# Kernel optimization log

Measured on AMD Instinct MI355X. Metric: run time of the kernel, lower is better.

## Reference

```python
"""Hybrid bidirectional encoder layer (DEPTH layers) applied to two request batches with shared weights.

Inputs:  x_prompt (BATCH, SEQ, D_MODEL), x_sample (DEC_BATCH, DEC_SEQ, D_MODEL), parameters.
Outputs: (y_prompt (BATCH, SEQ, D_MODEL), y_sample (DEC_BATCH, DEC_SEQ, D_MODEL)).

Per layer:
  x = x + 1/2 SwiGLU_1(RMSNorm(x))                                  (macaron half-step FFN)
  h = RMSNorm(x); P = h @ W_in  -> [gMLP u|v, diff-attn q|k|v, branch gates]
  A = chunked spatial gating  u * (W_s RMSNorm(v) + b)  over 128-token chunks, 8 channel groups
  B = differential attention (QK-norm, T5 relative bias, learned lambda, per-head RMSNorm)
  x = x + W_o( sigmoid(g_a) * A W_pa + sigmoid(g_b) * B W_pb )
  x = x + 1/2 SwiGLU_2(RMSNorm(x))
  x = RMSNorm(x)                                                     (Conformer block-final norm)
"""
import math
import jax
import jax.numpy as jnp
from jax import lax

D_MODEL = 1024
BATCH = 16
SEQ = 2048
DEPTH = 1
DEC_BATCH = 4
DEC_SEQ = 4096

D_FF = 2816
CHUNK = 128
A_WIDTH = 512
A_GROUPS = 8
A_GROUP_DIM = A_WIDTH // A_GROUPS
B_HEADS = 4
HEAD_DIM = 64
B_QK = B_HEADS * 2 * HEAD_DIM
B_V = B_HEADS * 2 * HEAD_DIM
Q_BLOCK = 128
N_BUCKETS = 32
MAX_DISTANCE = 128
IN_COLS = 2 * A_WIDTH + 2 * B_QK + B_V + 2 * D_MODEL
EPS = 1e-6


def rms_norm(x, g):
    xf = x.astype(jnp.float32)
    y = xf * lax.rsqrt(jnp.mean(xf * xf, axis=-1, keepdims=True) + EPS)
    return (y * g.astype(jnp.float32)).astype(x.dtype)


def swiglu_ffn(x, w_in, w_out):
    gate, up = jnp.split(x @ w_in, 2, axis=-1)
    return (jax.nn.silu(gate) * up) @ w_out


def rel_position_bucket(rel):
    half = N_BUCKETS // 2
    max_exact = half // 2
    bucket = jnp.where(rel > 0, half, 0).astype(jnp.int32)
    n = jnp.abs(rel)
    nf = jnp.maximum(n, 1).astype(jnp.float32)
    large = max_exact + (jnp.log(nf / max_exact) / math.log(MAX_DISTANCE / max_exact)
                         * (half - max_exact)).astype(jnp.int32)
    large = jnp.minimum(large, half - 1)
    return bucket + jnp.where(n < max_exact, n, large)


def spatial_gating(u, v, norm_g, w_s, b_s):
    B, S, _ = v.shape
    vc = rms_norm(v, norm_g).reshape(B, S // CHUNK, CHUNK, A_GROUPS, A_GROUP_DIM)
    s = jnp.einsum('gts,bcsgd->bctgd', w_s, vc) + b_s.T[None, None, :, :, None]
    return u * s.reshape(B, S, A_WIDTH)


def diff_attention(q, k, v, lam, rel_bias):
    B, S, H, _, dh = q.shape
    nq = S // Q_BLOCK
    qb = jnp.moveaxis(q.reshape(B, nq, Q_BLOCK, H, 2, dh), 1, 0)
    kpos = jnp.arange(S, dtype=jnp.int32)

    def one_block(args):
        qblk, start = args
        logits = jnp.einsum('bqhcd,bkhcd->bhcqk', qblk, k,
                            preferred_element_type=jnp.float32)
        qpos = start + jnp.arange(Q_BLOCK, dtype=jnp.int32)
        bias = rel_bias[rel_position_bucket(kpos[None, :] - qpos[:, None])].astype(jnp.float32)
        logits = logits + jnp.transpose(bias, (2, 0, 1))[None, :, None]
        p = jax.nn.softmax(logits, axis=-1)
        w = p[:, :, 0] - lam * p[:, :, 1]
        return jnp.einsum('bhqk,bkhe->bqhe', w.astype(v.dtype), v)

    starts = jnp.arange(nq, dtype=jnp.int32) * Q_BLOCK
    out = lax.map(one_block, (qb, starts))
    return jnp.moveaxis(out, 0, 1).reshape(B, S, H, 2 * dh)


def encoder_layer(x, layer_idx, rel_bias, ffn1_norm, ffn1_w_in, ffn1_w_out, mix_norm, w_in,
                  gate_bias, sgu_norm, sgu_w, sgu_b, q_norm, k_norm, lambda_q1, lambda_k1,
                  lambda_q2, lambda_k2, diff_subln, w_proj_a, w_proj_b, w_out,
                  ffn2_norm, ffn2_w_in, ffn2_w_out, final_norm):
    B, S, _ = x.shape
    x = x + 0.5 * swiglu_ffn(rms_norm(x, ffn1_norm), ffn1_w_in, ffn1_w_out)

    h = rms_norm(x, mix_norm)
    proj = h @ w_in
    c0 = 2 * A_WIDTH
    c1 = c0 + B_QK
    c2 = c1 + B_QK
    c3 = c2 + B_V
    uv, q, k, v, g = jnp.split(proj, [c0, c1, c2, c3], axis=-1)

    u, va = jnp.split(jax.nn.gelu(uv), 2, axis=-1)
    a_out = spatial_gating(u, va, sgu_norm, sgu_w, sgu_b)

    q = rms_norm(q.reshape(B, S, B_HEADS, 2, HEAD_DIM), q_norm) * (HEAD_DIM ** -0.5)
    k = rms_norm(k.reshape(B, S, B_HEADS, 2, HEAD_DIM), k_norm)
    v = v.reshape(B, S, B_HEADS, 2 * HEAD_DIM)
    lambda_init = 0.8 - 0.6 * math.exp(-0.3 * layer_idx)
    lam = (jnp.exp(jnp.sum(lambda_q1.astype(jnp.float32) * lambda_k1.astype(jnp.float32)))
           - jnp.exp(jnp.sum(lambda_q2.astype(jnp.float32) * lambda_k2.astype(jnp.float32)))
           + lambda_init)
    b_out = diff_attention(q, k, v, lam, rel_bias)
    b_out = (rms_norm(b_out, diff_subln) * (1.0 - lambda_init)).reshape(B, S, B_V)

    gates = jax.nn.sigmoid((g + gate_bias).astype(jnp.float32)).astype(x.dtype)
    g_a, g_b = jnp.split(gates, 2, axis=-1)
    merged = g_a * (a_out @ w_proj_a) + g_b * (b_out @ w_proj_b)
    x = x + merged @ w_out

    x = x + 0.5 * swiglu_ffn(rms_norm(x, ffn2_norm), ffn2_w_in, ffn2_w_out)
    return rms_norm(x, final_norm)


def setup_inputs(seed: int = 0) -> dict:
    key = jax.random.key(seed)
    ks = iter(jax.random.split(key, 40))
    nrm = lambda shape, s: jax.random.normal(next(ks), shape, jnp.float32) * s
    gain = lambda shape: 1.0 + nrm(shape, 0.01)
    L = DEPTH
    return {
        "x_prompt": nrm((BATCH, SEQ, D_MODEL), 1.0),
        "x_sample": nrm((DEC_BATCH, DEC_SEQ, D_MODEL), 1.0),
        "rel_bias": nrm((N_BUCKETS, B_HEADS), 0.5),
        "ffn1_norm": gain((L, D_MODEL)),
        "ffn1_w_in": nrm((L, D_MODEL, 2 * D_FF), D_MODEL ** -0.5),
        "ffn1_w_out": nrm((L, D_FF, D_MODEL), D_FF ** -0.5),
        "mix_norm": gain((L, D_MODEL)),
        "w_in": nrm((L, D_MODEL, IN_COLS), D_MODEL ** -0.5),
        "gate_bias": nrm((L, 2 * D_MODEL), 0.02),
        "sgu_norm": gain((L, A_WIDTH)),
        "sgu_w": nrm((L, A_GROUPS, CHUNK, CHUNK), CHUNK ** -0.5),
        "sgu_b": 1.0 + nrm((L, A_GROUPS, CHUNK), 0.02),
        "q_norm": gain((L, HEAD_DIM)),
        "k_norm": gain((L, HEAD_DIM)),
        "lambda_q1": nrm((L, HEAD_DIM), 0.1),
        "lambda_k1": nrm((L, HEAD_DIM), 0.1),
        "lambda_q2": nrm((L, HEAD_DIM), 0.1),
        "lambda_k2": nrm((L, HEAD_DIM), 0.1),
        "diff_subln": gain((L, 2 * HEAD_DIM)),
        "w_proj_a": nrm((L, A_WIDTH, D_MODEL), A_WIDTH ** -0.5),
        "w_proj_b": nrm((L, B_V, D_MODEL), B_V ** -0.5),
        "w_out": nrm((L, D_MODEL, D_MODEL), D_MODEL ** -0.5),
        "ffn2_norm": gain((L, D_MODEL)),
        "ffn2_w_in": nrm((L, D_MODEL, 2 * D_FF), D_MODEL ** -0.5),
        "ffn2_w_out": nrm((L, D_FF, D_MODEL), D_FF ** -0.5),
        "final_norm": gain((L, D_MODEL)),
    }


def reference(x_prompt, x_sample, rel_bias, ffn1_norm, ffn1_w_in, ffn1_w_out, mix_norm, w_in,
              gate_bias, sgu_norm, sgu_w, sgu_b, q_norm, k_norm, lambda_q1, lambda_k1,
              lambda_q2, lambda_k2, diff_subln, w_proj_a, w_proj_b, w_out,
              ffn2_norm, ffn2_w_in, ffn2_w_out, final_norm):
    y_prompt = x_prompt
    y_sample = x_sample
    for l in range(DEPTH):
        layer_params = (ffn1_norm[l], ffn1_w_in[l], ffn1_w_out[l], mix_norm[l], w_in[l],
                        gate_bias[l], sgu_norm[l], sgu_w[l], sgu_b[l], q_norm[l], k_norm[l],
                        lambda_q1[l], lambda_k1[l], lambda_q2[l], lambda_k2[l], diff_subln[l],
                        w_proj_a[l], w_proj_b[l], w_out[l], ffn2_norm[l], ffn2_w_in[l],
                        ffn2_w_out[l], final_norm[l])
        y_prompt = encoder_layer(y_prompt, l, rel_bias, *layer_params)
        y_sample = encoder_layer(y_sample, l, rel_bias, *layer_params)
    return (y_prompt, y_sample)
```

## Files before the change

kernel.hip:

```cpp
#include <hip/hip_runtime.h>
#include <hip/hip_cooperative_groups.h>
#include <cstdio>
#include <cstdint>
namespace cg = cooperative_groups;

#define LAS __attribute__((address_space(3)))
typedef unsigned short bf16_t;
typedef short bf16x8 __attribute__((ext_vector_type(8)));
typedef short s16x4 __attribute__((ext_vector_type(4)));
typedef float f32x4 __attribute__((ext_vector_type(4)));
typedef float f32x2 __attribute__((ext_vector_type(2)));
typedef unsigned u32x4 __attribute__((ext_vector_type(4)));
typedef unsigned u32x2 __attribute__((ext_vector_type(2)));
typedef __bf16 bf16x2_t __attribute__((ext_vector_type(2)));

constexpr int DM = 1024, DFF = 2816, MP = 32768, MS = 16384, MT = MP + MS;
constexpr int NSEQ_P = 16, SEQ_P = 2048, NSEQ_S = 4, SEQ_S = 4096;
constexpr int NA1 = 2560, NG = 2048, NIN = NA1 + NG;
constexpr float EPS = 1e-6f;
constexpr float LOG2E = 1.4426950408889634f;
constexpr float QSCALE = 0.125f * LOG2E;

constexpr size_t MiB = 1u << 20;
constexpr size_t WS_STA = 0, WS_STV = 3 * MiB;
constexpr size_t WS_W1IN = 6 * MiB;
constexpr size_t WS_W1OUT = WS_W1IN + (size_t)5632 * 1024 * 2;
constexpr size_t WS_WIN = WS_W1OUT + (size_t)1024 * 2816 * 2;
constexpr size_t WS_WP = WS_WIN + (size_t)4608 * 1024 * 2;
constexpr size_t WS_WO = WS_WP + (size_t)1024 * 1024 * 2;
constexpr size_t WS_W2IN = WS_WO + (size_t)1024 * 1024 * 2;
constexpr size_t WS_W2OUT = WS_W2IN + (size_t)5632 * 1024 * 2;
constexpr size_t WS_SGUW = WS_W2OUT + (size_t)1024 * 2816 * 2;
constexpr size_t WS_R = 53 * MiB;
static_assert(WS_SGUW + 8 * 128 * 128 * 2 <= WS_R, "weights fit");
constexpr size_t WS_XB = WS_R;
constexpr size_t WS_MG = WS_R;
constexpr size_t WS_UQ = WS_R + 96 * MiB;
constexpr size_t WS_XB2 = WS_UQ;
constexpr size_t WS_VA = WS_R + 192 * MiB;
constexpr size_t WS_KB = WS_R + 240 * MiB;
constexpr size_t WS_VB = WS_R + 288 * MiB;
constexpr size_t WS_GA = WS_R + 192 * MiB;
constexpr size_t WS_GB = WS_R + 288 * MiB;
constexpr size_t WS_ACT = WS_R + 192 * MiB;
constexpr size_t WS_END = WS_ACT + (size_t)MT * DFF * 2;
static_assert(WS_END <= 512 * MiB, "workspace");

constexpr int LDS_BYTES = 147456;

__device__ __forceinline__ unsigned cvtpk(float lo, float hi) { f32x2 v = {lo, hi}; bf16x2_t b = __builtin_convertvector(v, bf16x2_t); return __builtin_bit_cast(unsigned, b); }
__device__ __forceinline__ float bflo(unsigned w) { return __uint_as_float(w << 16); }
__device__ __forceinline__ float bfhi(unsigned w) { return __uint_as_float(w & 0xffff0000u); }
__device__ __forceinline__ float fast_rcp(float x) { return __builtin_amdgcn_rcpf(x); }
__device__ __forceinline__ float fast_exp2(float x) { return __builtin_amdgcn_exp2f(x); }
__device__ __forceinline__ float sigmoidf_(float x) { return fast_rcp(1.0f + fast_exp2(-LOG2E * x)); }
__device__ __forceinline__ float siluf_(float x) { return x * sigmoidf_(x); }
__device__ __forceinline__ float gelu_tanh(float x) { const float z = x + 0.044715f * x * x * x; return x * fast_rcp(1.0f + fast_exp2((-2.0f * 0.7978845608028654f * LOG2E) * z)); }
__device__ __forceinline__ float wave_sum(float v) {
#pragma unroll
    for (int o = 1; o < 64; o <<= 1) v += __shfl_xor(v, o);
    return v;
}
__device__ __forceinline__ float rstd_from(const float* st, int row, int np, float inv_dim) {
    float s = 0.f;
    if (np == 1) s = st[(size_t)row * 16];
    else { const f32x4* p = (const f32x4*)(st + (size_t)row * 16);
#pragma unroll 4
        for (int i = 0; i < np / 4; ++i) { const f32x4 v = p[i]; s += (v[0] + v[1]) + (v[2] + v[3]); } }
    return __builtin_amdgcn_rsqf(s * inv_dim + EPS);
}

namespace pg8 {
constexpr int BM = 256, BK = 64, HALF = 128, HTB = HALF * BK * 2, STAGE_BYTES = 8 * HTB, NXCD = 8, WGM = 8;
__host__ __device__ __forceinline__ int lds_byte(int r, int c) { const int st = (r >> 4) * 2 + (c >> 5), rr = r & 15, cc = c & 31, ob = rr * 64 + cc * 2; return st * 1024 + (ob ^ (((ob >> 9) & 1) << 5)); }
__host__ __device__ __forceinline__ void stage_rc(int b, int& R, int& C) { const int st = b / 1024, sb = b % 1024, swz = sb ^ (((sb >> 9) & 1) << 5); R = (st >> 1) * 16 + swz / 64; C = (st & 1) * 32 + (swz % 64) / 2; }
__host__ __device__ __forceinline__ int perm32(int rho) { const int n = rho >> 4, i = rho & 15; return 8 * (i >> 2) + 4 * n + (i & 3); }

struct Unit { int pm, pn; };
struct Gemm { const bf16_t* A; const bf16_t* Bt; int M, N, K; };

struct StaticOrder {
    int nM, nN, nwg, G, c;
    __device__ void init(int M, int N, int G_, int c_) { nM = M / BM; nN = N / BM; nwg = nM * nN; G = G_; c = c_; }
    __device__ bool next(int i, Unit& u) const {
        const long L = (long)i * G + c; if (L >= nwg) return false;
        int wgid = (int)L; { const int q = nwg / NXCD, r = nwg % NXCD, xcd = wgid % NXCD, off = wgid / NXCD; wgid = (xcd < r ? xcd * (q + 1) : r * (q + 1) + (xcd - r) * q) + off; }
        const int nig = WGM * nN, gid = wgid / nig, fm = gid * WGM, gsz = (nM - fm) < WGM ? (nM - fm) : WGM;
        u.pm = fm + ((wgid % nig) % gsz); u.pn = (wgid % nig) / gsz; return true;
    }
};

template <class Epi>
__device__ __forceinline__ void gemm_phase(LAS unsigned char* lds, const Gemm g, const StaticOrder& S, const Epi& E) {
    const int tid = threadIdx.x, wid = __builtin_amdgcn_readfirstlane(tid >> 6), lane = tid & 63, wr = wid >> 2, wc = wid & 3, fr = lane & 15, fq = lane >> 4;
    const int K = g.K, nt = K / BK;
    unsigned voffA[2], voffB[2];
#pragma unroll
    for (int i = 0; i < 2; ++i) { int R, C; stage_rc(tid * 16 + i * 8192, R, C); const int Rb = (R & ~31) + perm32(R & 31);
        voffA[i] = (unsigned)(R * K + C) * 2u; voffB[i] = (unsigned)(Rb * K + C) * 2u; }
    const size_t kstep = (size_t)(BK * 2);
    const size_t hstep = (size_t)HALF * K * 2;
    const size_t tstep = 2 * hstep;
    const unsigned ldsw = (unsigned)wid * 1024u;
    const int aoff = lds_byte(wr * 64 + fr, fq * 8), boff = lds_byte(wc * 32 + fr, fq * 8);
#define PG8_SA(b, h) (((b) * 2 + (h)) * HTB)
#define PG8_SB(b, h) ((4 + (b) * 2 + (h)) * HTB)
#define PG8_STAGE(bufoff, gbase, voff) do { _Pragma("unroll") for (int _i = 0; _i < 2; ++_i) \
        __builtin_amdgcn_global_load_lds((const unsigned*)((const char*)(gbase) + (voff)[_i]), (LAS unsigned*)(lds + (bufoff) + ldsw + _i * 8192), 16, 0, 0); } while (0)
#define PG8_LDA(dst, b, h) do { _Pragma("unroll") for (int m = 0; m < 4; ++m) _Pragma("unroll") for (int k = 0; k < 2; ++k) dst[m][k] = *(const LAS bf16x8*)(lds + PG8_SA(b, h) + aoff + m * 2048 + k * 1024); } while (0)
#define PG8_LDB(dst, b, h) do { _Pragma("unroll") for (int n = 0; n < 2; ++n) _Pragma("unroll") for (int k = 0; k < 2; ++k) dst[n][k] = *(const LAS bf16x8*)(lds + PG8_SB(b, h) + boff + n * 2048 + k * 1024); } while (0)
#define PG8_MMA(ai, bj, At, Bt) do { __builtin_amdgcn_s_setprio(1); _Pragma("unroll") for (int m = 0; m < 4; ++m) _Pragma("unroll") for (int n = 0; n < 2; ++n) _Pragma("unroll") for (int k = 0; k < 2; ++k) \
        acc[ai][bj][m][n] = __builtin_amdgcn_mfma_f32_16x16x32_bf16(Bt[n][k], At[m][k], acc[ai][bj][m][n], 0, 0, 0); __builtin_amdgcn_s_setprio(0); } while (0)
#define PG8_WAIT_V(n) asm volatile("s_waitcnt vmcnt(" #n ")" ::: "memory")
#define PG8_WAIT_L(n) asm volatile("s_waitcnt lgkmcnt(" #n ")" ::: "memory")
#define PG8_BAR __builtin_amdgcn_s_barrier()
#define PG8_SCHED __builtin_amdgcn_sched_barrier(0)
    Unit cur, nxt; int ui = 0;
    if (!S.next(0, cur)) return;
    f32x4 acc[2][2][4][2];
#pragma unroll
    for (int a = 0; a < 2; ++a)
#pragma unroll
        for (int b = 0; b < 2; ++b)
#pragma unroll
            for (int m = 0; m < 4; ++m)
#pragma unroll
                for (int n = 0; n < 2; ++n) acc[a][b][m][n] = (f32x4){0.f, 0.f, 0.f, 0.f};
    bf16x8 At[4][2], B0[2][2], B1[2][2];
    const char* cA = (const char*)g.A + (size_t)cur.pm * tstep; const char* cB = (const char*)g.Bt + (size_t)cur.pn * tstep;
    PG8_STAGE(PG8_SB(0, 0), cB, voffB); PG8_STAGE(PG8_SB(0, 1), cB + hstep, voffB); PG8_STAGE(PG8_SA(0, 0), cA, voffA); PG8_STAGE(PG8_SA(0, 1), cA + hstep, voffA);
    if (wr == 1) PG8_BAR;
    PG8_WAIT_V(2); PG8_BAR;
    PG8_STAGE(PG8_SB(1, 0), cB + kstep, voffB); PG8_STAGE(PG8_SA(1, 0), cA + kstep, voffA); PG8_STAGE(PG8_SB(1, 1), cB + hstep + kstep, voffB);
    PG8_WAIT_V(6); PG8_BAR;
    for (;;) {
        const bool has_next = S.next(ui + 1, nxt);
        const char* nA = has_next ? (const char*)g.A + (size_t)nxt.pm * tstep : cA; const char* nB = has_next ? (const char*)g.Bt + (size_t)nxt.pn * tstep : cB;
        for (int t = 0; t < nt; t += 2) {
            const bool last = (t == nt - 2);
            const char* a1 = cA + (size_t)(t + 1) * kstep;
            const char* a2 = last ? nA : cA + (size_t)(t + 2) * kstep; const char* b2 = last ? nB : cB + (size_t)(t + 2) * kstep;
            const char* a3 = a2 + kstep; const char* b3 = b2 + kstep;
            if constexpr (Epi::MIDK > 0) { if (t == Epi::MIDK) E.mid(acc, cur, wr, wc, fr, fq); }
            PG8_LDB(B0, 0, 0); PG8_LDB(B1, 0, 1); PG8_SCHED; PG8_LDA(At, 0, 0); PG8_STAGE(PG8_SA(1, 1), a1 + hstep, voffA);
            PG8_WAIT_V(8); PG8_WAIT_L(0); PG8_BAR; PG8_MMA(0, 0, At, B0); PG8_MMA(0, 1, At, B1); PG8_BAR; PG8_SCHED;
            PG8_LDA(At, 0, 1); PG8_STAGE(PG8_SB(0, 0), b2, voffB); PG8_STAGE(PG8_SB(0, 1), b2 + hstep, voffB); PG8_STAGE(PG8_SA(0, 0), a2, voffA);
            PG8_WAIT_V(8); PG8_WAIT_L(0); PG8_BAR; PG8_MMA(1, 0, At, B0); PG8_MMA(1, 1, At, B1); PG8_BAR; PG8_SCHED;
            PG8_LDB(B0, 1, 0); PG8_LDB(B1, 1, 1); PG8_SCHED; PG8_LDA(At, 1, 0); PG8_STAGE(PG8_SA(0, 1), a2 + hstep, voffA);
            PG8_WAIT_V(8); PG8_WAIT_L(0); PG8_BAR; PG8_MMA(0, 0, At, B0); PG8_MMA(0, 1, At, B1); PG8_BAR; PG8_SCHED;
            PG8_LDA(At, 1, 1); PG8_STAGE(PG8_SB(1, 0), b3, voffB); PG8_STAGE(PG8_SB(1, 1), b3 + hstep, voffB); PG8_STAGE(PG8_SA(1, 0), a3, voffA);
            PG8_WAIT_V(8); PG8_WAIT_L(0); PG8_BAR; PG8_MMA(1, 0, At, B0); PG8_MMA(1, 1, At, B1); PG8_BAR; PG8_SCHED;
        }
        if (wr == 0) PG8_BAR;
        E(acc, cur, wr, wc, fr, fq);
        if (!has_next) break;
#pragma unroll
        for (int a = 0; a < 2; ++a)
#pragma unroll
            for (int b = 0; b < 2; ++b)
#pragma unroll
                for (int m = 0; m < 4; ++m)
#pragma unroll
                    for (int n = 0; n < 2; ++n) acc[a][b][m][n] = (f32x4){0.f, 0.f, 0.f, 0.f};
        cur = nxt; cA = nA; cB = nB; ++ui;
        if (wr == 1) PG8_BAR;
    }
    PG8_WAIT_V(0);
    PG8_BAR;
#undef PG8_SA
#undef PG8_SB
#undef PG8_STAGE
#undef PG8_LDA
#undef PG8_LDB
#undef PG8_MMA
#undef PG8_WAIT_V
#undef PG8_WAIT_L
#undef PG8_BAR
#undef PG8_SCHED
}
}
using pg8::Unit;
typedef f32x4 Acc[2][2][4][2];
#define FENCE() asm volatile("" ::: "memory")

struct EpiSwiGLU {
    static constexpr int MIDK = 0;
    bf16_t* O; const float* st; int np;
    __device__ __forceinline__ void mid(Acc&, const Unit&, int, int, int, int) const {}
    __device__ __forceinline__ void operator()(const Acc& acc, const Unit& u, int wr, int wc, int fr, int fq) const {
        const int col = u.pn * 128 + wc * 32 + fq * 8;
#pragma unroll
        for (int ai = 0; ai < 2; ++ai)
#pragma unroll
            for (int m = 0; m < 4; ++m) {
                const int r = u.pm * 256 + ai * 128 + wr * 64 + m * 16 + fr;
                const float rs = rstd_from(st, r, np, 1.0f / 1024.0f);
                float o[8];
#pragma unroll
                for (int n = 0; n < 2; ++n)
#pragma unroll
                    for (int e = 0; e < 4; ++e) { const float gv = acc[ai][0][m][n][e] * rs, uv = acc[ai][1][m][n][e] * rs; o[4 * n + e] = siluf_(gv) * uv; }
                u32x4 w; w.x = cvtpk(o[0], o[1]); w.y = cvtpk(o[2], o[3]); w.z = cvtpk(o[4], o[5]); w.w = cvtpk(o[6], o[7]);
                *(u32x4*)(O + (size_t)r * DFF + col) = w;
            }
    }
};

struct EpiRes {
    static constexpr int MIDK = 0;
    const float* baseA; const float* baseB; float* out; bf16_t* xb; float* st; float scale;
    __device__ __forceinline__ void mid(Acc&, const Unit&, int, int, int, int) const {}
    __device__ __forceinline__ void operator()(const Acc& acc, const Unit& u, int wr, int wc, int fr, int fq) const {
        const int col = u.pn * 256 + wc * 32 + fq * 8;
#pragma unroll
        for (int ai = 0; ai < 2; ++ai)
#pragma unroll
            for (int m = 0; m < 4; ++m) {
                const int r = u.pm * 256 + ai * 128 + wr * 64 + m * 16 + fr;
                const float* bp = (r < MP ? baseA : baseB) + (size_t)r * DM + col;
                float q = 0.f;
#pragma unroll
                for (int bj = 0; bj < 2; ++bj) {
                    const f32x4 b0 = *(const f32x4*)(bp + bj * 128), b1 = *(const f32x4*)(bp + bj * 128 + 4);
                    const f32x4 v0 = b0 + acc[ai][bj][m][0] * scale, v1 = b1 + acc[ai][bj][m][1] * scale;
                    float* op = out + (size_t)r * DM + col + bj * 128;
                    *(f32x4*)op = v0; *(f32x4*)(op + 4) = v1;
                    q += (v0[0] * v0[0] + v0[1] * v0[1]) + (v0[2] * v0[2] + v0[3] * v0[3]) + (v1[0] * v1[0] + v1[1] * v1[1]) + (v1[2] * v1[2] + v1[3] * v1[3]);
                    if (xb) { u32x4 w; w.x = cvtpk(v0[0], v0[1]); w.y = cvtpk(v0[2], v0[3]); w.z = cvtpk(v1[0], v1[1]); w.w = cvtpk(v1[2], v1[3]);
                        *(u32x4*)(xb + (size_t)r * DM + col + bj * 128) = w; }
                }
                q += __shfl_xor(q, 16); q += __shfl_xor(q, 32);
                if (fq == 0) st[(size_t)r * 16 + u.pn * 4 + wc] = q;
                if (m & 1) FENCE();
            }
    }
};

struct EpiMixA {
    static constexpr int MIDK = 0;
    bf16_t* UQ; bf16_t* VA; bf16_t* KB; bf16_t* VB; const float* st; float* stv; const float* qn; const float* kn;
    __device__ __forceinline__ void mid(Acc&, const Unit&, int, int, int, int) const {}
    __device__ __forceinline__ void operator()(const Acc& acc, const Unit& u, int wr, int wc, int fr, int fq) const {
        const int t = u.pn;
        if (t < 4 || t >= 8) {
            bf16_t* base; int pitch, c0; const bool act = t < 4;
            if (t < 2) { base = UQ; pitch = DM; c0 = 256 * t; } else if (t < 4) { base = VA; pitch = 512; c0 = 256 * (t - 2); } else { base = VB; pitch = 512; c0 = 256 * (t - 8); }
            const int col = c0 + wc * 32 + fq * 8;
#pragma unroll
            for (int ai = 0; ai < 2; ++ai)
#pragma unroll
                for (int m = 0; m < 4; ++m) {
                    const int r = u.pm * 256 + ai * 128 + wr * 64 + m * 16 + fr;
                    const float rs = rstd_from(st, r, 16, 1.0f / 1024.0f);
                    float q = 0.f;
#pragma unroll
                    for (int bj = 0; bj < 2; ++bj) {
                        float o[8];
#pragma unroll
                        for (int n = 0; n < 2; ++n)
#pragma unroll
                            for (int e = 0; e < 4; ++e) { float v = acc[ai][bj][m][n][e] * rs; if (act) v = gelu_tanh(v); o[4 * n + e] = v; q += v * v; }
                        u32x4 w; w.x = cvtpk(o[0], o[1]); w.y = cvtpk(o[2], o[3]); w.z = cvtpk(o[4], o[5]); w.w = cvtpk(o[6], o[7]);
                        *(u32x4*)(base + (size_t)r * pitch + col + bj * 128) = w;
                    }
                    if (t == 2 || t == 3) { q += __shfl_xor(q, 16); q += __shfl_xor(q, 32); if (fq == 0) stv[(size_t)r * 16 + (t - 2) * 4 + wc] = q; }
                }
        } else {
            const bool isq = t < 6;
            const float* gn = isq ? qn : kn; const float sc = isq ? QSCALE : 1.0f;
            f32x4 gv[2][2];
#pragma unroll
            for (int bj = 0; bj < 2; ++bj)
#pragma unroll
                for (int n = 0; n < 2; ++n) gv[bj][n] = *(const f32x4*)(gn + 32 * bj + 8 * fq + 4 * n) * sc;
            bf16_t* base = isq ? (UQ + 512 + 256 * (t - 4)) : (KB + 256 * (t - 6));
            const int pitch = isq ? DM : 512;
            const int col = wc * 64 + fq * 8;
#pragma unroll
            for (int ai = 0; ai < 2; ++ai)
#pragma unroll
                for (int m = 0; m < 4; ++m) {
                    const int r = u.pm * 256 + ai * 128 + wr * 64 + m * 16 + fr;
                    const float rs = rstd_from(st, r, 16, 1.0f / 1024.0f);
                    f32x4 v[2][2]; float q = 0.f;
#pragma unroll
                    for (int bj = 0; bj < 2; ++bj)
#pragma unroll
                        for (int n = 0; n < 2; ++n) { v[bj][n] = acc[ai][bj][m][n] * rs; const f32x4 x = v[bj][n]; q += (x[0] * x[0] + x[1] * x[1]) + (x[2] * x[2] + x[3] * x[3]); }
                    q += __shfl_xor(q, 16); q += __shfl_xor(q, 32);
                    const float rq = __builtin_amdgcn_rsqf(q * (1.0f / 64.0f) + EPS);
#pragma unroll
                    for (int bj = 0; bj < 2; ++bj) {
                        const f32x4 a = v[bj][0] * gv[bj][0] * rq, b = v[bj][1] * gv[bj][1] * rq;
                        u32x4 w; w.x = cvtpk(a[0], a[1]); w.y = cvtpk(a[2], a[3]); w.z = cvtpk(b[0], b[1]); w.w = cvtpk(b[2], b[3]);
                        *(u32x4*)(base + (size_t)r * pitch + col + bj * 32) = w;
                    }
                }
        }
    }
};

struct EpiGate {
    static constexpr int MIDK = 0;
    bf16_t* GA; bf16_t* GB; const float* st; const float* gbias;
    __device__ __forceinline__ void mid(Acc&, const Unit&, int, int, int, int) const {}
    __device__ __forceinline__ void operator()(const Acc& acc, const Unit& u, int wr, int wc, int fr, int fq) const {
        bf16_t* base = u.pn < 4 ? GA : GB; const int col = (u.pn & 3) * 256 + wc * 32 + fq * 8;
        const float* bp = gbias + u.pn * 256 + wc * 32 + fq * 8;
        f32x4 bv[2][2];
#pragma unroll
        for (int bj = 0; bj < 2; ++bj)
#pragma unroll
            for (int n = 0; n < 2; ++n) bv[bj][n] = *(const f32x4*)(bp + bj * 128 + 4 * n);
#pragma unroll
        for (int ai = 0; ai < 2; ++ai)
#pragma unroll
            for (int m = 0; m < 4; ++m) {
                const int r = u.pm * 256 + ai * 128 + wr * 64 + m * 16 + fr;
                const float rs = rstd_from(st, r, 16, 1.0f / 1024.0f);
#pragma unroll
                for (int bj = 0; bj < 2; ++bj) {
                    float o[8];
#pragma unroll
                    for (int n = 0; n < 2; ++n)
#pragma unroll
                        for (int e = 0; e < 4; ++e) o[4 * n + e] = sigmoidf_(acc[ai][bj][m][n][e] * rs + bv[bj][n][e]);
                    u32x4 w; w.x = cvtpk(o[0], o[1]); w.y = cvtpk(o[2], o[3]); w.z = cvtpk(o[4], o[5]); w.w = cvtpk(o[6], o[7]);
                    *(u32x4*)(base + (size_t)r * DM + col + bj * 128) = w;
                }
            }
    }
};

struct EpiMerge {
    static constexpr int MIDK = 8;
    const bf16_t* GA; const bf16_t* GB; bf16_t* MG;
    __device__ __forceinline__ void mid(Acc& acc, const Unit& u, int wr, int wc, int fr, int fq) const {
        int col = u.pn * 256 + wc * 32 + fq * 8, rb = u.pm * 256 + wr * 64 + fr;
        asm volatile("" : "+v"(col), "+v"(rb));
#pragma unroll
        for (int ai = 0; ai < 2; ++ai)
#pragma unroll
            for (int m = 0; m < 4; ++m) {
                const int r = rb + ai * 128 + m * 16;
#pragma unroll
                for (int bj = 0; bj < 2; ++bj) {
                    const u32x4 a = *(const u32x4*)(GA + (size_t)r * DM + col + bj * 128), b = *(const u32x4*)(GB + (size_t)r * DM + col + bj * 128);
                    f32x4 r0, r1;
                    r0[0] = bflo(a.x) * fast_rcp(bflo(b.x)); r0[1] = bfhi(a.x) * fast_rcp(bfhi(b.x)); r0[2] = bflo(a.y) * fast_rcp(bflo(b.y)); r0[3] = bfhi(a.y) * fast_rcp(bfhi(b.y));
                    r1[0] = bflo(a.z) * fast_rcp(bflo(b.z)); r1[1] = bfhi(a.z) * fast_rcp(bfhi(b.z)); r1[2] = bflo(a.w) * fast_rcp(bflo(b.w)); r1[3] = bfhi(a.w) * fast_rcp(bfhi(b.w));
                    acc[ai][bj][m][0] *= r0; acc[ai][bj][m][1] *= r1;
                }
                if (m & 1) FENCE();
            }
    }
    __device__ __forceinline__ void operator()(const Acc& acc, const Unit& u, int wr, int wc, int fr, int fq) const {
        const int col = u.pn * 256 + wc * 32 + fq * 8;
#pragma unroll
        for (int ai = 0; ai < 2; ++ai)
#pragma unroll
            for (int m = 0; m < 4; ++m) {
                const int r = u.pm * 256 + ai * 128 + wr * 64 + m * 16 + fr;
#pragma unroll
                for (int bj = 0; bj < 2; ++bj) {
                    const u32x4 b = *(const u32x4*)(GB + (size_t)r * DM + col + bj * 128);
                    const f32x4 v0 = acc[ai][bj][m][0], v1 = acc[ai][bj][m][1];
                    u32x4 w; w.x = cvtpk(v0[0] * bflo(b.x), v0[1] * bfhi(b.x)); w.y = cvtpk(v0[2] * bflo(b.y), v0[3] * bfhi(b.y));
                    w.z = cvtpk(v1[0] * bflo(b.z), v1[1] * bfhi(b.z)); w.w = cvtpk(v1[2] * bflo(b.w), v1[3] * bfhi(b.w));
                    *(u32x4*)(MG + (size_t)r * DM + col + bj * 128) = w;
                }
                if (m & 1) FENCE();
            }
    }
};

struct Params { const float* in[26]; float* out; unsigned char* ws; int ph_lo, ph_hi; };

__device__ __forceinline__ void transpose_item(const float* W, int ldw, int k0, int srccol0, const float* gain, bf16_t* dst, int dpitch, int drow0, int dk0, LAS float* scr, int lane) {
#pragma unroll 8
    for (int i = 0; i < 32; ++i) { const int kk = 2 * i + (lane >> 5); float v = W[(size_t)(k0 + kk) * ldw + srccol0 + (lane & 31)]; if (gain) v *= gain[k0 + kk]; scr[kk * 33 + (lane & 31)] = v; }
    asm volatile("s_waitcnt lgkmcnt(0)" ::: "memory");
    const int c = lane & 7;
#pragma unroll
    for (int j = 0; j < 4; ++j) { const int n = (lane >> 3) + 8 * j; const LAS float* s = scr + (8 * c) * 33 + n;
        u32x4 o; o.x = cvtpk(s[0 * 33], s[1 * 33]); o.y = cvtpk(s[2 * 33], s[3 * 33]); o.z = cvtpk(s[4 * 33], s[5 * 33]); o.w = cvtpk(s[6 * 33], s[7 * 33]);
        *(u32x4*)(dst + (size_t)(drow0 + n) * dpitch + dk0 + k0 + 8 * c) = o; }
    asm volatile("s_waitcnt lgkmcnt(0)" ::: "memory");
}
__device__ __forceinline__ int map_ffn_in(int n) { const int pn = n >> 8, p = n & 255; return p < 128 ? 128 * pn + p : DFF + 128 * pn + (p - 128); }
__device__ __forceinline__ int map_win(int n) { if (n < 1024 || n >= 2048) return n; const int pn = n >> 8, p = n & 255, bj = p >> 7, wc = (p & 127) >> 5, j = p & 31; return 256 * pn + 64 * wc + 32 * bj + j; }

__device__ __forceinline__ void prologue(const Params& P, LAS unsigned char* lds, int gw, int NGW, int wave, int lane) {
    unsigned char* ws = P.ws;
    LAS float* scr = (LAS float*)(lds + wave * 16384);
    constexpr int I_IN = 16 * 176, I_OUT = 44 * 32, I_WIN = 16 * 144, I_P = 8 * 32, I_O = 16 * 32;
    constexpr int NITEMS = 2 * I_IN + 2 * I_OUT + I_WIN + 2 * I_P + I_O;
    for (int it = gw; it < NITEMS; it += NGW) {
        int r = it;
        if (r < 2 * I_IN) { const int w = r / I_IN; r -= w * I_IN; const int kb = r / 176, nb = r % 176;
            transpose_item(P.in[w ? 23 : 4], 2 * DFF, 64 * kb, map_ffn_in(32 * nb), P.in[w ? 22 : 3], (bf16_t*)(ws + (w ? WS_W2IN : WS_W1IN)), 1024, 32 * nb, 0, scr, lane); continue; }
        r -= 2 * I_IN;
        if (r < 2 * I_OUT) { const int w = r / I_OUT; r -= w * I_OUT; const int kb = r / 32, nb = r % 32;
            transpose_item(P.in[w ? 24 : 5], DM, 64 * kb, 32 * nb, nullptr, (bf16_t*)(ws + (w ? WS_W2OUT : WS_W1OUT)), DFF, 32 * nb, 0, scr, lane); continue; }
        r -= 2 * I_OUT;
        if (r < I_WIN) { const int kb = r / 144, nb = r % 144;
            transpose_item(P.in[7], NIN, 64 * kb, map_win(32 * nb), P.in[6], (bf16_t*)(ws + WS_WIN), 1024, 32 * nb, 0, scr, lane); continue; }
        r -= I_WIN;
        if (r < 2 * I_P) { const int w = r / I_P; r -= w * I_P; const int kb = r / 32, nb = r % 32;
            transpose_item(P.in[w ? 20 : 19], DM, 64 * kb, 32 * nb, nullptr, (bf16_t*)(ws + WS_WP), 1024, 32 * nb, w ? 512 : 0, scr, lane); continue; }
        r -= 2 * I_P;
        { const int kb = r / 32, nb = r % 32; transpose_item(P.in[21], DM, 64 * kb, 32 * nb, nullptr, (bf16_t*)(ws + WS_WO), 1024, 32 * nb, 0, scr, lane); }
    }
    { bf16_t* d = (bf16_t*)(ws + WS_SGUW); const float* s = P.in[10];
      for (int i = gw * 64 + lane; i < 8 * 128 * 128; i += NGW * 64) { const int lo = i & 31, hi = i & ~31, f = lo >> 3, e = lo & 7; const int src = hi + (e < 4 ? 4 * f + e : 16 + 4 * f + e - 4);
          const unsigned w = cvtpk(s[src], 0.f); d[i] = (bf16_t)(w & 0xffffu); } }
    { bf16_t* xb = (bf16_t*)(ws + WS_XB); float* st = (float*)(ws + WS_STA);
      for (int m = gw; m < MT; m += NGW) {
          const float* xr = (m < MP ? P.in[0] + (size_t)m * DM : P.in[1] + (size_t)(m - MP) * DM);
          const f32x4* x4 = (const f32x4*)xr + lane; f32x4 v[4]; float s = 0.f;
#pragma unroll
          for (int j = 0; j < 4; ++j) { v[j] = x4[64 * j]; s += (v[j][0] * v[j][0] + v[j][1] * v[j][1]) + (v[j][2] * v[j][2] + v[j][3] * v[j][3]); }
          s = wave_sum(s);
          u32x2* o = (u32x2*)(xb + (size_t)m * DM) + lane;
#pragma unroll
          for (int j = 0; j < 4; ++j) { u32x2 w; w.x = cvtpk(v[j][0], v[j][1]); w.y = cvtpk(v[j][2], v[j][3]); o[64 * j] = w; }
          if (lane == 0) st[(size_t)m * 16] = s;
      } }
}

constexpr int AT_KP = 272, AT_VP = 288;
constexpr int AT_KB = 64 * AT_KP, AT_VB = 64 * AT_VP;
constexpr int AT_K0 = 0, AT_V0 = 2 * AT_KB, AT_TAB = AT_V0 + 2 * AT_VB;
static_assert(AT_TAB + 260 * 4 <= 131072, "attention LDS");

__device__ __forceinline__ s16x4 tr_read(const LAS unsigned char* p) { return __builtin_bit_cast(s16x4, __builtin_amdgcn_ds_read_tr16_b64_v4i16((LAS s16x4*)p)); }

__device__ __forceinline__ int t5_bucket(int rel) {
    int b = rel > 0 ? 16 : 0; const int n = rel < 0 ? -rel : rel;
    if (n < 8) return b + n;
    const float nf = (float)n;
    int large = 8 + (int)(logf(nf / 8.0f) / 2.772588722239781f * 8.0f);
    large = large < 15 ? large : 15;
    return b + large;
}

__device__ __forceinline__ void attn_unit(LAS unsigned char* lds, int seq, int h, int qb, bf16_t* UQ, const bf16_t* KB, const bf16_t* VB, const float* rel_bias, const float* subln, float lam, float bmax) {
    const int tid = threadIdx.x, lane = tid & 63, w = __builtin_amdgcn_readfirstlane(tid >> 6), r16 = lane & 15, fq = lane >> 4;
    int row0, S; if (seq < NSEQ_P) { row0 = seq * SEQ_P; S = SEQ_P; } else { row0 = MP + (seq - NSEQ_P) * SEQ_S; S = SEQ_S; }
    const int q0 = qb * 128, NT = S / 64;
    LAS float* tab = (LAS float*)(lds + AT_TAB);
    if (tid < 257) tab[tid] = LOG2E * (rel_bias[t5_bucket(tid - 128) * 4 + h] - bmax);
    bf16x8 qf[2][2];
    { const bf16_t* qp = UQ + (size_t)(row0 + q0 + 16 * w + r16) * DM + 512 + 128 * h + 8 * fq;
#pragma unroll
      for (int c = 0; c < 2; ++c)
#pragma unroll
          for (int kk = 0; kk < 2; ++kk) qf[c][kk] = *(const bf16x8*)(qp + 64 * c + 32 * kk); }
    f32x4 o[2][8];
#pragma unroll
    for (int c = 0; c < 2; ++c)
#pragma unroll
        for (int d = 0; d < 8; ++d) o[c][d] = (f32x4){0.f, 0.f, 0.f, 0.f};
    float l0 = 0.f, l1 = 0.f;
    const int skey = tid >> 4, sch = tid & 15;
    const bf16_t* kg = KB + (size_t)(row0 + skey) * 512 + 128 * h + 8 * sch;
    const bf16_t* vg = VB + (size_t)(row0 + skey) * 512 + 128 * h + 8 * sch;
    const int kdst = skey * AT_KP + sch * 16, vdst = skey * AT_VP + sch * 16;
    u32x4 kr[2], vr[2];
#pragma unroll
    for (int i = 0; i < 2; ++i) { kr[i] = *(const u32x4*)(kg + (size_t)i * 32 * 512); vr[i] = *(const u32x4*)(vg + (size_t)i * 32 * 512); }
#pragma unroll
    for (int i = 0; i < 2; ++i) { *(LAS u32x4*)(lds + AT_K0 + kdst + i * 32 * AT_KP) = kr[i]; *(LAS u32x4*)(lds + AT_V0 + vdst + i * 32 * AT_VP) = vr[i]; }
    __syncthreads();
    const int qrow = q0 + 16 * w;
    const int kfo = r16 * AT_KP + fq * 16;
    const int vfo = (4 * fq + (r16 >> 2)) * AT_VP + (r16 & 3) * 8;
    for (int t = 0; t < NT; ++t) {
        const int buf = t & 1, k0 = t * 64;
        if (t + 1 < NT) {
#pragma unroll
            for (int i = 0; i < 2; ++i) { kr[i] = *(const u32x4*)(kg + (size_t)((t + 1) * 64 + i * 32) * 512); vr[i] = *(const u32x4*)(vg + (size_t)((t + 1) * 64 + i * 32) * 512); }
        }
        const LAS unsigned char* Kb = lds + AT_K0 + buf * AT_KB + kfo;
        const LAS unsigned char* Vb = lds + AT_V0 + buf * AT_VB + vfo;
        f32x4 s[2][4];
#pragma unroll
        for (int kt = 0; kt < 4; ++kt)
#pragma unroll
            for (int c = 0; c < 2; ++c) {
                f32x4 a = (f32x4){0.f, 0.f, 0.f, 0.f};
#pragma unroll
                for (int kk = 0; kk < 2; ++kk) { const bf16x8 kf = *(const LAS bf16x8*)(Kb + kt * 16 * AT_KP + (64 * c + 32 * kk) * 2); a = __builtin_amdgcn_mfma_f32_16x16x32_bf16(kf, qf[c][kk], a, 0, 0, 0); }
                s[c][kt] = a;
            }
        const int relmax = k0 + 63 - qrow, relmin = k0 - (qrow + 15);
        if (relmax <= -128 || relmin >= 128) {
            const float tb = relmin >= 128 ? tab[256] : tab[0];
#pragma unroll
            for (int kt = 0; kt < 4; ++kt)
#pragma unroll
                for (int j = 0; j < 4; ++j) { s[0][kt][j] += tb; s[1][kt][j] += tb; }
        } else {
            const int rb = k0 + 4 * fq - (qrow + r16) + 128;
#pragma unroll
            for (int kt = 0; kt < 4; ++kt)
#pragma unroll
                for (int j = 0; j < 4; ++j) { int idx = rb + 16 * kt + j; idx = idx < 0 ? 0 : (idx > 256 ? 256 : idx); const float tb = tab[idx]; s[0][kt][j] += tb; s[1][kt][j] += tb; }
        }
        bf16x8 pf[2][2];
#pragma unroll
        for (int c = 0; c < 2; ++c) {
            float ls = 0.f;
#pragma unroll
            for (int kt = 0; kt < 4; ++kt)
#pragma unroll
                for (int j = 0; j < 4; ++j) { const float p = fast_exp2(s[c][kt][j]); s[c][kt][j] = p; ls += p; }
            if (c == 0) l0 += ls; else l1 += ls;
#pragma unroll
            for (int si = 0; si < 2; ++si) {
                u32x4 wv; wv.x = cvtpk(s[c][2 * si][0], s[c][2 * si][1]); wv.y = cvtpk(s[c][2 * si][2], s[c][2 * si][3]);
                wv.z = cvtpk(s[c][2 * si + 1][0], s[c][2 * si + 1][1]); wv.w = cvtpk(s[c][2 * si + 1][2], s[c][2 * si + 1][3]);
                pf[c][si] = __builtin_bit_cast(bf16x8, wv);
            }
        }
#pragma unroll
        for (int dt = 0; dt < 8; ++dt)
#pragma unroll
            for (int si = 0; si < 2; ++si) {
                const s16x4 lo = tr_read(Vb + (32 * si) * AT_VP + dt * 32), hi = tr_read(Vb + (32 * si + 16) * AT_VP + dt * 32);
                const bf16x8 vf = (bf16x8){lo[0], lo[1], lo[2], lo[3], hi[0], hi[1], hi[2], hi[3]};
                o[0][dt] = __builtin_amdgcn_mfma_f32_16x16x32_bf16(vf, pf[0][si], o[0][dt], 0, 0, 0);
                o[1][dt] = __builtin_amdgcn_mfma_f32_16x16x32_bf16(vf, pf[1][si], o[1][dt], 0, 0, 0);
            }
        if (t + 1 < NT) {
            const int nb = buf ^ 1;
#pragma unroll
            for (int i = 0; i < 2; ++i) { *(LAS u32x4*)(lds + AT_K0 + nb * AT_KB + kdst + i * 32 * AT_KP) = kr[i]; *(LAS u32x4*)(lds + AT_V0 + nb * AT_VB + vdst + i * 32 * AT_VP) = vr[i]; }
        }
        __syncthreads();
    }
    l0 += __shfl_xor(l0, 16); l0 += __shfl_xor(l0, 32); l1 += __shfl_xor(l1, 16); l1 += __shfl_xor(l1, 32);
    const float i0 = 1.0f / l0, i1 = lam / l1;
    float ss = 0.f;
#pragma unroll
    for (int dt = 0; dt < 8; ++dt)
#pragma unroll
        for (int j = 0; j < 4; ++j) { const float v = o[0][dt][j] * i0 - o[1][dt][j] * i1; o[0][dt][j] = v; ss += v * v; }
    ss += __shfl_xor(ss, 16); ss += __shfl_xor(ss, 32);
    const float rs = __builtin_amdgcn_rsqf(ss * (1.0f / 128.0f) + EPS) * 0.8f;
    bf16_t* op = UQ + (size_t)(row0 + q0 + 16 * w + r16) * DM + 512 + 128 * h + 4 * fq;
#pragma unroll
    for (int dt = 0; dt < 8; ++dt) {
        const f32x4 gsl = *(const f32x4*)(subln + 16 * dt + 4 * fq);
        u32x2 wv; wv.x = cvtpk(o[0][dt][0] * rs * gsl[0], o[0][dt][1] * rs * gsl[1]); wv.y = cvtpk(o[0][dt][2] * rs * gsl[2], o[0][dt][3] * rs * gsl[3]);
        *(u32x2*)(op + 16 * dt) = wv;
    }
}

constexpr int SG_P = 144, SG_TILE = 128 * SG_P;
__device__ __forceinline__ void sgu_unit(LAS unsigned char* lds, int x, bf16_t* UQ, const bf16_t* VA, const float* stv, const float* sgn, const bf16_t* SW, const float* sgb) {
    const int tid = threadIdx.x, lane = tid & 63, w = __builtin_amdgcn_readfirstlane(tid >> 6), r16 = lane & 15, fq = lane >> 4;
    const int chunk = x >> 1, half = x & 1, r0 = chunk * 128;
#pragma unroll
    for (int i = 0; i < 8; ++i) {
        const int id = tid + 512 * i, s = id >> 5, ch = id & 31, g2 = ch >> 3, d8 = ch & 7;
        const u32x4 v = *(const u32x4*)(VA + (size_t)(r0 + s) * 512 + 256 * half + 8 * ch);
        const float rs = rstd_from(stv, r0 + s, 8, 1.0f / 512.0f);
        const f32x4 g0 = *(const f32x4*)(sgn + 256 * half + 8 * ch), g1 = *(const f32x4*)(sgn + 256 * half + 8 * ch + 4);
        u32x4 o; o.x = cvtpk(bflo(v.x) * rs * g0[0], bfhi(v.x) * rs * g0[1]); o.y = cvtpk(bflo(v.y) * rs * g0[2], bfhi(v.y) * rs * g0[3]);
        o.z = cvtpk(bflo(v.z) * rs * g1[0], bfhi(v.z) * rs * g1[1]); o.w = cvtpk(bflo(v.w) * rs * g1[2], bfhi(v.w) * rs * g1[3]);
        *(LAS u32x4*)(lds + g2 * SG_TILE + s * SG_P + d8 * 16) = o;
    }
    __syncthreads();
    const int g2 = w & 3, th = w >> 2, g = 4 * half + g2;
    const LAS unsigned char* tb = lds + g2 * SG_TILE + (4 * fq + (r16 >> 2)) * SG_P + (r16 & 3) * 8;
    bf16x8 af[4][4];
#pragma unroll
    for (int dt = 0; dt < 4; ++dt)
#pragma unroll
        for (int ks = 0; ks < 4; ++ks) { const s16x4 lo = tr_read(tb + (32 * ks) * SG_P + dt * 32), hi = tr_read(tb + (32 * ks + 16) * SG_P + dt * 32);
            af[dt][ks] = (bf16x8){lo[0], lo[1], lo[2], lo[3], hi[0], hi[1], hi[2], hi[3]}; }
#pragma unroll
    for (int tt = 0; tt < 4; ++tt) {
        const int t = 64 * th + 16 * tt + r16;
        bf16x8 bfr[4];
#pragma unroll
        for (int ks = 0; ks < 4; ++ks) bfr[ks] = *(const bf16x8*)(SW + ((size_t)(g * 128 + t) * 128 + 32 * ks + 8 * fq));
        const float bt = sgb[g * 128 + t];
        bf16_t* up = UQ + (size_t)(r0 + t) * DM + 64 * g + 4 * fq;
#pragma unroll
        for (int dt = 0; dt < 4; ++dt) {
            f32x4 a = (f32x4){0.f, 0.f, 0.f, 0.f};
#pragma unroll
            for (int ks = 0; ks < 4; ++ks) a = __builtin_amdgcn_mfma_f32_16x16x32_bf16(af[dt][ks], bfr[ks], a, 0, 0, 0);
            const u32x2 uv = *(const u32x2*)(up + 16 * dt);
            u32x2 wv; wv.x = cvtpk(bflo(uv.x) * (a[0] + bt), bfhi(uv.x) * (a[1] + bt)); wv.y = cvtpk(bflo(uv.y) * (a[2] + bt), bfhi(uv.y) * (a[3] + bt));
            *(u32x2*)(up + 16 * dt) = wv;
        }
    }
    __syncthreads();
}

constexpr int N_PHASES = 11;
__global__ void __launch_bounds__(512, 2) fwd_megakernel(Params P) {
    extern __shared__ __attribute__((aligned(16))) unsigned char lds_raw[];
    LAS unsigned char* lds = (LAS unsigned char*)lds_raw;
    cg::grid_group grid = cg::this_grid();
    const int tid = threadIdx.x, lane = tid & 63, wave = __builtin_amdgcn_readfirstlane(tid >> 6);
    const int G = gridDim.x, bx = blockIdx.x, vcu = (G % 8 == 0) ? (bx % 8) * (G / 8) + bx / 8 : bx;
    unsigned char* ws = P.ws;
    const int lo = P.ph_lo, hi = P.ph_hi;
#define IN(k) (lo <= (k) && (k) < hi)
#define SEAM(k) do { if (IN(k) && IN((k) + 1)) grid.sync(); } while (0)
    float* STA = (float*)(ws + WS_STA); float* STV = (float*)(ws + WS_STV);
    bf16_t* XB = (bf16_t*)(ws + WS_XB); bf16_t* UQ = (bf16_t*)(ws + WS_UQ); bf16_t* ACT = (bf16_t*)(ws + WS_ACT);

    if (IN(0)) { prologue(P, lds, vcu * 8 + wave, G * 8, wave, lane); }
    SEAM(0);
    if (IN(1)) {
        pg8::Gemm g{XB, (const bf16_t*)(ws + WS_W1IN), MT, 2 * DFF, DM}; pg8::StaticOrder S; S.init(MT, 2 * DFF, G, bx);
        EpiSwiGLU E{ACT, STA, 1}; pg8::gemm_phase(lds, g, S, E);
    }
    SEAM(1);
    if (IN(2)) {
        pg8::Gemm g{ACT, (const bf16_t*)(ws + WS_W1OUT), MT, DM, DFF}; pg8::StaticOrder S; S.init(MT, DM, G, bx);
        EpiRes E{P.in[0], P.in[1] - (size_t)MP * DM, P.out, XB, STA, 0.5f}; pg8::gemm_phase(lds, g, S, E);
    }
    SEAM(2);
    if (IN(3)) {
        pg8::Gemm g{XB, (const bf16_t*)(ws + WS_WIN), MT, NA1, DM}; pg8::StaticOrder S; S.init(MT, NA1, G, bx);
        EpiMixA E{UQ, (bf16_t*)(ws + WS_VA), (bf16_t*)(ws + WS_KB), (bf16_t*)(ws + WS_VB), STA, STV, P.in[12], P.in[13]}; pg8::gemm_phase(lds, g, S, E);
    }
    SEAM(3);
    if (IN(4)) {
        const float d1 = wave_sum(P.in[14][lane] * P.in[15][lane]), d2 = wave_sum(P.in[16][lane] * P.in[17][lane]);
        const float lam = expf(d1) - expf(d2) + 0.2f;
        float mq = fabsf(P.in[12][lane]), mk = fabsf(P.in[13][lane]), mb = fmaxf(P.in[2][lane], P.in[2][64 + lane]);
#pragma unroll
        for (int o = 1; o < 64; o <<= 1) { mq = fmaxf(mq, __shfl_xor(mq, o)); mk = fmaxf(mk, __shfl_xor(mk, o)); mb = fmaxf(mb, __shfl_xor(mb, o)); }
        const float bmax = 8.0f * mq * mk + mb;
        const bf16_t* KB = (const bf16_t*)(ws + WS_KB); const bf16_t* VB = (const bf16_t*)(ws + WS_VB);
        for (int i = vcu; i < NSEQ_S * 4 * 32; i += G) { const int sh = i >> 5, qb = i & 31; attn_unit(lds, NSEQ_P + (sh >> 2), sh & 3, qb, UQ, KB, VB, P.in[2], P.in[18], lam, bmax); }
        for (int i = vcu; i < NSEQ_P * 4 * 16; i += G) { const int sh = i >> 4, qb = i & 15; attn_unit(lds, sh >> 2, sh & 3, qb, UQ, KB, VB, P.in[2], P.in[18], lam, bmax); }
        for (int x = vcu; x < (MT / 128) * 2; x += G) sgu_unit(lds, x, UQ, (const bf16_t*)(ws + WS_VA), STV, P.in[9], (const bf16_t*)(ws + WS_SGUW), P.in[11]);
    }
    SEAM(4);
    if (IN(5)) {
        pg8::Gemm g{XB, (const bf16_t*)(ws + WS_WIN) + (size_t)NA1 * DM, MT, NG, DM}; pg8::StaticOrder S; S.init(MT, NG, G, bx);
        EpiGate E{(bf16_t*)(ws + WS_GA), (bf16_t*)(ws + WS_GB), STA, P.in[8]}; pg8::gemm_phase(lds, g, S, E);
    }
    SEAM(5);
    if (IN(6)) {
        pg8::Gemm g{UQ, (const bf16_t*)(ws + WS_WP), MT, DM, DM}; pg8::StaticOrder S; S.init(MT, DM, G, bx);
        EpiMerge E{(const bf16_t*)(ws + WS_GA), (const bf16_t*)(ws + WS_GB), (bf16_t*)(ws + WS_MG)}; pg8::gemm_phase(lds, g, S, E);
    }
    SEAM(6);
    if (IN(7)) {
        pg8::Gemm g{(const bf16_t*)(ws + WS_MG), (const bf16_t*)(ws + WS_WO), MT, DM, DM}; pg8::StaticOrder S; S.init(MT, DM, G, bx);
        EpiRes E{P.out, P.out, P.out, (bf16_t*)(ws + WS_XB2), STA, 1.0f}; pg8::gemm_phase(lds, g, S, E);
    }
    SEAM(7);
    if (IN(8)) {
        pg8::Gemm g{(const bf16_t*)(ws + WS_XB2), (const bf16_t*)(ws + WS_W2IN), MT, 2 * DFF, DM}; pg8::StaticOrder S; S.init(MT, 2 * DFF, G, bx);
        EpiSwiGLU E{ACT, STA, 16}; pg8::gemm_phase(lds, g, S, E);
    }
    SEAM(8);
    if (IN(9)) {
        pg8::Gemm g{ACT, (const bf16_t*)(ws + WS_W2OUT), MT, DM, DFF}; pg8::StaticOrder S; S.init(MT, DM, G, bx);
        EpiRes E{P.out, P.out, P.out, nullptr, STA, 0.5f}; pg8::gemm_phase(lds, g, S, E);
    }
    SEAM(9);
    if (IN(10)) {
        const float* fn = P.in[25];
        f32x4 gv[4];
#pragma unroll
        for (int j = 0; j < 4; ++j) gv[j] = ((const f32x4*)fn)[lane + 64 * j];
        for (int m = vcu * 8 + wave; m < MT; m += G * 8) {
            const float rs = rstd_from(STA, m, 16, 1.0f / 1024.0f);
            f32x4* x4 = (f32x4*)(P.out + (size_t)m * DM) + lane;
#pragma unroll
            for (int j = 0; j < 4; ++j) x4[64 * j] = x4[64 * j] * gv[j] * rs;
        }
    }
#undef IN
#undef SEAM
}

#ifndef MK_SPLIT
#define MK_SPLIT 0
#endif
extern "C" void kernel_launch(void* const* d_in, const int* in_sizes, int n_in, void* d_out, int out_size, void* d_ws, size_t ws_size, hipStream_t stream) {
    static int grid = 0;
    if (grid == 0) {
        if (n_in != 26 || out_size != MT * DM || ws_size < WS_END) { fprintf(stderr, "kernel_launch: unexpected shapes: n_in %d out %d ws %zu (need %zu)\n", n_in, out_size, ws_size, (size_t)WS_END); grid = -1; return; }
        int dev = 0, cus = 0, per_cu = 0;
        hipGetDevice(&dev); hipDeviceGetAttribute(&cus, hipDeviceAttributeMultiprocessorCount, dev);
        if (hipFuncSetAttribute((const void*)fwd_megakernel, hipFuncAttributeMaxDynamicSharedMemorySize, LDS_BYTES) != hipSuccess) { fprintf(stderr, "kernel_launch: hipFuncSetAttribute failed\n"); grid = -1; return; }
        if (hipOccupancyMaxActiveBlocksPerMultiprocessor(&per_cu, (const void*)fwd_megakernel, 512, LDS_BYTES) != hipSuccess || per_cu < 1) { fprintf(stderr, "kernel_launch: occupancy query says %d\n", per_cu); per_cu = 1; }
        (void)hipGetLastError();
        grid = cus * 1;
    }
    if (grid < 0) return;
    Params p{};
    for (int i = 0; i < 26; ++i) p.in[i] = (const float*)d_in[i];
    p.out = (float*)d_out; p.ws = (unsigned char*)d_ws;
#if MK_SPLIT
    for (int k = 0; k < N_PHASES; ++k) { p.ph_lo = k; p.ph_hi = k + 1; hipLaunchKernelGGL(fwd_megakernel, dim3(grid), dim3(512), LDS_BYTES, stream, p); }
#else
    p.ph_lo = 0; p.ph_hi = N_PHASES;
    void* args[] = {&p};
    hipError_t e = hipLaunchCooperativeKernel((const void*)fwd_megakernel, dim3(grid), dim3(512), args, LDS_BYTES, stream);
    if (e != hipSuccess) fprintf(stderr, "kernel_launch: cooperative launch failed: %s (grid %d)\n", hipGetErrorString(e), grid);
#endif
}
```

Before: 3.423 ms.

## Add XCD-hierarchical grid barrier, bf16 residual stream, and vectorized epilogues

Replaces the cooperative grid.sync at phase seams with a hierarchical barrier that counts arrivals per XCD and then across XCDs, using atomics in a workspace control block that is zeroed by a memset before each launch. The residual stream is kept in bf16 (XB) rather than fp32 in the output buffer, so the EpiRes epilogues read bf16 residuals with prefetching and skip the fp32 output writes; the final norm then writes fp32 from bf16. Epilogues compute per-row RMS stats for eight rows at once with shuffles, and the sigmoid, GELU and SiLU math is vectorized with rstd folded into the exp constants. The transpose and input-norm loops are batched to issue more loads before use. Keeping the residual in bf16 adds rounding error across the layer, and the custom barrier relies on spin-waits with timeout fallbacks.

```diff
diff --git a/kernel.hip b/kernel.hip
--- a/kernel.hip
+++ b/kernel.hip
@@ -34,7 +34,7 @@
 constexpr size_t WS_R = 53 * MiB;
 static_assert(WS_SGUW + 8 * 128 * 128 * 2 <= WS_R, "weights fit");
 constexpr size_t WS_XB = WS_R;
-constexpr size_t WS_MG = WS_R;
+constexpr size_t WS_MG = WS_R + 192 * MiB;
 constexpr size_t WS_UQ = WS_R + 96 * MiB;
 constexpr size_t WS_XB2 = WS_UQ;
 constexpr size_t WS_VA = WS_R + 192 * MiB;
@@ -44,7 +44,9 @@
 constexpr size_t WS_GB = WS_R + 288 * MiB;
 constexpr size_t WS_ACT = WS_R + 192 * MiB;
 constexpr size_t WS_END = WS_ACT + (size_t)MT * DFF * 2;
-static_assert(WS_END <= 512 * MiB, "workspace");
+constexpr size_t WS_CTL = WS_END, CTL_BYTES = 16384;
+static_assert(WS_CTL + CTL_BYTES <= 512 * MiB, "workspace");
+constexpr int MISC_OFF = 131072;
 
 constexpr int LDS_BYTES = 147456;
 
@@ -56,6 +58,10 @@
 __device__ __forceinline__ float sigmoidf_(float x) { return fast_rcp(1.0f + fast_exp2(-LOG2E * x)); }
 __device__ __forceinline__ float siluf_(float x) { return x * sigmoidf_(x); }
 __device__ __forceinline__ float gelu_tanh(float x) { const float z = x + 0.044715f * x * x * x; return x * fast_rcp(1.0f + fast_exp2((-2.0f * 0.7978845608028654f * LOG2E) * z)); }
+__device__ __forceinline__ f32x4 exp2_4(f32x4 t) { return (f32x4){fast_exp2(t[0]), fast_exp2(t[1]), fast_exp2(t[2]), fast_exp2(t[3])}; }
+__device__ __forceinline__ f32x4 rcp_4(f32x4 t) { return (f32x4){fast_rcp(t[0]), fast_rcp(t[1]), fast_rcp(t[2]), fast_rcp(t[3])}; }
+__device__ __forceinline__ f32x4 sig_from_negl2(f32x4 t) { return rcp_4(exp2_4(t) + 1.0f); }
+__device__ __forceinline__ u32x2 pack4(f32x4 v) { u32x2 w; w.x = cvtpk(v[0], v[1]); w.y = cvtpk(v[2], v[3]); return w; }
 __device__ __forceinline__ float wave_sum(float v) {
 #pragma unroll
     for (int o = 1; o < 64; o <<= 1) v += __shfl_xor(v, o);
@@ -68,6 +74,19 @@
 #pragma unroll 4
         for (int i = 0; i < np / 4; ++i) { const f32x4 v = p[i]; s += (v[0] + v[1]) + (v[2] + v[3]); } }
     return __builtin_amdgcn_rsqf(s * inv_dim + EPS);
+}
+
+
+__device__ __forceinline__ void rstd8(const float* st, int rbase, int fq, float inv_dim, float (&rs)[2][4]) {
+    f32x4 v[2][4];
+#pragma unroll
+    for (int ai = 0; ai < 2; ++ai)
+#pragma unroll
+        for (int m = 0; m < 4; ++m) v[ai][m] = *(const f32x4*)(st + (size_t)(rbase + ai * 128 + m * 16) * 16 + 4 * fq);
+#pragma unroll
+    for (int ai = 0; ai < 2; ++ai)
+#pragma unroll
+        for (int m = 0; m < 4; ++m) { float q = (v[ai][m][0] + v[ai][m][1]) + (v[ai][m][2] + v[ai][m][3]); q += __shfl_xor(q, 16); q += __shfl_xor(q, 32); rs[ai][m] = __builtin_amdgcn_rsqf(q * inv_dim + EPS); }
 }
 
 namespace pg8 {
@@ -185,54 +204,74 @@
 
 struct EpiSwiGLU {
     static constexpr int MIDK = 0;
-    bf16_t* O; const float* st; int np;
+    bf16_t* O; const float* st;
     __device__ __forceinline__ void mid(Acc&, const Unit&, int, int, int, int) const {}
     __device__ __forceinline__ void operator()(const Acc& acc, const Unit& u, int wr, int wc, int fr, int fq) const {
         const int col = u.pn * 128 + wc * 32 + fq * 8;
+        float rsv[2][4]; rstd8(st, u.pm * 256 + wr * 64 + fr, fq, 1.0f / 1024.0f, rsv);
 #pragma unroll
         for (int ai = 0; ai < 2; ++ai)
 #pragma unroll
             for (int m = 0; m < 4; ++m) {
                 const int r = u.pm * 256 + ai * 128 + wr * 64 + m * 16 + fr;
-                const float rs = rstd_from(st, r, np, 1.0f / 1024.0f);
-                float o[8];
-#pragma unroll
-                for (int n = 0; n < 2; ++n)
-#pragma unroll
-                    for (int e = 0; e < 4; ++e) { const float gv = acc[ai][0][m][n][e] * rs, uv = acc[ai][1][m][n][e] * rs; o[4 * n + e] = siluf_(gv) * uv; }
-                u32x4 w; w.x = cvtpk(o[0], o[1]); w.y = cvtpk(o[2], o[3]); w.z = cvtpk(o[4], o[5]); w.w = cvtpk(o[6], o[7]);
+                const float rs = rsv[ai][m], nrs = -LOG2E * rs, irs2 = fast_rcp(rs * rs);
+                u32x4 w;
+#pragma unroll
+                for (int n = 0; n < 2; ++n) {
+                    const f32x4 ga = acc[ai][0][m][n], ua = acc[ai][1][m][n];
+                    const f32x4 sg = rcp_4(exp2_4(ga * nrs) * irs2 + irs2);
+                    const u32x2 pk = pack4((ga * ua) * sg);
+                    if (n == 0) { w.x = pk.x; w.y = pk.y; } else { w.z = pk.x; w.w = pk.y; }
+                }
                 *(u32x4*)(O + (size_t)r * DFF + col) = w;
             }
     }
 };
 
+template <bool RES_BF16, bool OUT_F32>
 struct EpiRes {
     static constexpr int MIDK = 0;
-    const float* baseA; const float* baseB; float* out; bf16_t* xb; float* st; float scale;
+    const float* baseA; const float* baseB; const bf16_t* resb; float* out; bf16_t* xb; float* st; float scale;
     __device__ __forceinline__ void mid(Acc&, const Unit&, int, int, int, int) const {}
     __device__ __forceinline__ void operator()(const Acc& acc, const Unit& u, int wr, int wc, int fr, int fq) const {
         const int col = u.pn * 256 + wc * 32 + fq * 8;
-#pragma unroll
-        for (int ai = 0; ai < 2; ++ai)
-#pragma unroll
-            for (int m = 0; m < 4; ++m) {
-                const int r = u.pm * 256 + ai * 128 + wr * 64 + m * 16 + fr;
-                const float* bp = (r < MP ? baseA : baseB) + (size_t)r * DM + col;
-                float q = 0.f;
+        const int rb = u.pm * 256 + wr * 64 + fr;
+        const float* bbase = RES_BF16 ? nullptr : (rb < MP ? baseA : baseB) + (size_t)rb * DM + col;
+        const bf16_t* rbase = RES_BF16 ? resb + (size_t)rb * DM + col : nullptr;
+        f32x4 pre[2][2][2]; u32x4 preb[2][2];
+#pragma unroll
+        for (int bj = 0; bj < 2; ++bj) {
+            if constexpr (RES_BF16) preb[0][bj] = *(const u32x4*)(rbase + bj * 128);
+            else { pre[0][bj][0] = *(const f32x4*)(bbase + bj * 128); pre[0][bj][1] = *(const f32x4*)(bbase + bj * 128 + 4); }
+        }
+#pragma unroll
+        for (int i = 0; i < 8; ++i) {
+            const int ai = i >> 2, m = i & 3, cb = i & 1, nb = cb ^ 1;
+            if (i < 7) { const int ai2 = (i + 1) >> 2, m2 = (i + 1) & 3; const size_t ro = (size_t)(ai2 * 128 + m2 * 16) * DM;
 #pragma unroll
                 for (int bj = 0; bj < 2; ++bj) {
-                    const f32x4 b0 = *(const f32x4*)(bp + bj * 128), b1 = *(const f32x4*)(bp + bj * 128 + 4);
-                    const f32x4 v0 = b0 + acc[ai][bj][m][0] * scale, v1 = b1 + acc[ai][bj][m][1] * scale;
-                    float* op = out + (size_t)r * DM + col + bj * 128;
-                    *(f32x4*)op = v0; *(f32x4*)(op + 4) = v1;
-                    q += (v0[0] * v0[0] + v0[1] * v0[1]) + (v0[2] * v0[2] + v0[3] * v0[3]) + (v1[0] * v1[0] + v1[1] * v1[1]) + (v1[2] * v1[2] + v1[3] * v1[3]);
-                    if (xb) { u32x4 w; w.x = cvtpk(v0[0], v0[1]); w.y = cvtpk(v0[2], v0[3]); w.z = cvtpk(v1[0], v1[1]); w.w = cvtpk(v1[2], v1[3]);
-                        *(u32x4*)(xb + (size_t)r * DM + col + bj * 128) = w; }
+                    if constexpr (RES_BF16) preb[nb][bj] = *(const u32x4*)(rbase + ro + bj * 128);
+                    else { pre[nb][bj][0] = *(const f32x4*)(bbase + ro + bj * 128); pre[nb][bj][1] = *(const f32x4*)(bbase + ro + bj * 128 + 4); }
                 }
-                q += __shfl_xor(q, 16); q += __shfl_xor(q, 32);
-                if (fq == 0) st[(size_t)r * 16 + u.pn * 4 + wc] = q;
-                if (m & 1) FENCE();
             }
+            FENCE();
+            const int r = rb + ai * 128 + m * 16;
+            float q = 0.f;
+#pragma unroll
+            for (int bj = 0; bj < 2; ++bj) {
+                f32x4 b0, b1;
+                if constexpr (RES_BF16) { const u32x4 w = preb[cb][bj]; b0 = (f32x4){bflo(w.x), bfhi(w.x), bflo(w.y), bfhi(w.y)}; b1 = (f32x4){bflo(w.z), bfhi(w.z), bflo(w.w), bfhi(w.w)}; }
+                else { b0 = pre[cb][bj][0]; b1 = pre[cb][bj][1]; }
+                const f32x4 v0 = b0 + acc[ai][bj][m][0] * scale, v1 = b1 + acc[ai][bj][m][1] * scale;
+                if constexpr (OUT_F32) { float* op = out + (size_t)r * DM + col + bj * 128; *(f32x4*)op = v0; *(f32x4*)(op + 4) = v1; }
+                q += (v0[0] * v0[0] + v0[1] * v0[1]) + (v0[2] * v0[2] + v0[3] * v0[3]) + (v1[0] * v1[0] + v1[1] * v1[1]) + (v1[2] * v1[2] + v1[3] * v1[3]);
+                if (xb) { u32x4 w; w.x = cvtpk(v0[0], v0[1]); w.y = cvtpk(v0[2], v0[3]); w.z = cvtpk(v1[0], v1[1]); w.w = cvtpk(v1[2], v1[3]);
+                    *(u32x4*)(xb + (size_t)r * DM + col + bj * 128) = w; }
+            }
+            q += __shfl_xor(q, 16); q += __shfl_xor(q, 32);
+            if (fq == 0) st[(size_t)r * 16 + u.pn * 4 + wc] = q;
+            FENCE();
+        }
     }
 };
 
@@ -246,21 +285,30 @@
             bf16_t* base; int pitch, c0; const bool act = t < 4;
             if (t < 2) { base = UQ; pitch = DM; c0 = 256 * t; } else if (t < 4) { base = VA; pitch = 512; c0 = 256 * (t - 2); } else { base = VB; pitch = 512; c0 = 256 * (t - 8); }
             const int col = c0 + wc * 32 + fq * 8;
+            float rsv[2][4]; rstd8(st, u.pm * 256 + wr * 64 + fr, fq, 1.0f / 1024.0f, rsv);
 #pragma unroll
             for (int ai = 0; ai < 2; ++ai)
 #pragma unroll
                 for (int m = 0; m < 4; ++m) {
                     const int r = u.pm * 256 + ai * 128 + wr * 64 + m * 16 + fr;
-                    const float rs = rstd_from(st, r, 16, 1.0f / 1024.0f);
+                    const float rs = rsv[ai][m], irs = fast_rcp(rs);
+                    const float k1 = (-2.0f * 0.7978845608028654f * LOG2E) * rs, k3 = (-2.0f * 0.7978845608028654f * LOG2E * 0.044715f) * rs * rs * rs;
                     float q = 0.f;
 #pragma unroll
                     for (int bj = 0; bj < 2; ++bj) {
-                        float o[8];
-#pragma unroll
-                        for (int n = 0; n < 2; ++n)
-#pragma unroll
-                            for (int e = 0; e < 4; ++e) { float v = acc[ai][bj][m][n][e] * rs; if (act) v = gelu_tanh(v); o[4 * n + e] = v; q += v * v; }
-                        u32x4 w; w.x = cvtpk(o[0], o[1]); w.y = cvtpk(o[2], o[3]); w.z = cvtpk(o[4], o[5]); w.w = cvtpk(o[6], o[7]);
+                        u32x4 w;
+#pragma unroll
+                        for (int n = 0; n < 2; ++n) {
+                            f32x4 v;
+                            if (act) {
+                                const f32x4 a = acc[ai][bj][m][n];
+                                const f32x4 t = a * ((a * a) * k3 + k1);
+                                v = a * rcp_4(exp2_4(t) * irs + irs);
+                            } else v = acc[ai][bj][m][n] * rs;
+                            if (t == 2 || t == 3) { const f32x4 v2 = v * v; q += (v2[0] + v2[1]) + (v2[2] + v2[3]); }
+                            const u32x2 pk = pack4(v);
+                            if (n == 0) { w.x = pk.x; w.y = pk.y; } else { w.z = pk.x; w.w = pk.y; }
+                        }
                         *(u32x4*)(base + (size_t)r * pitch + col + bj * 128) = w;
                     }
                     if (t == 2 || t == 3) { q += __shfl_xor(q, 16); q += __shfl_xor(q, 32); if (fq == 0) stv[(size_t)r * 16 + (t - 2) * 4 + wc] = q; }
@@ -276,12 +324,13 @@
             bf16_t* base = isq ? (UQ + 512 + 256 * (t - 4)) : (KB + 256 * (t - 6));
             const int pitch = isq ? DM : 512;
             const int col = wc * 64 + fq * 8;
+            float rsv[2][4]; rstd8(st, u.pm * 256 + wr * 64 + fr, fq, 1.0f / 1024.0f, rsv);
 #pragma unroll
             for (int ai = 0; ai < 2; ++ai)
 #pragma unroll
                 for (int m = 0; m < 4; ++m) {
                     const int r = u.pm * 256 + ai * 128 + wr * 64 + m * 16 + fr;
-                    const float rs = rstd_from(st, r, 16, 1.0f / 1024.0f);
+                    const float rs = rsv[ai][m];
                     f32x4 v[2][2]; float q = 0.f;
 #pragma unroll
                     for (int bj = 0; bj < 2; ++bj)
@@ -311,21 +360,18 @@
 #pragma unroll
         for (int bj = 0; bj < 2; ++bj)
 #pragma unroll
-            for (int n = 0; n < 2; ++n) bv[bj][n] = *(const f32x4*)(bp + bj * 128 + 4 * n);
+            for (int n = 0; n < 2; ++n) bv[bj][n] = *(const f32x4*)(bp + bj * 128 + 4 * n) * (-LOG2E);
+        float rsv[2][4]; rstd8(st, u.pm * 256 + wr * 64 + fr, fq, 1.0f / 1024.0f, rsv);
 #pragma unroll
         for (int ai = 0; ai < 2; ++ai)
 #pragma unroll
             for (int m = 0; m < 4; ++m) {
                 const int r = u.pm * 256 + ai * 128 + wr * 64 + m * 16 + fr;
-                const float rs = rstd_from(st, r, 16, 1.0f / 1024.0f);
+                const float nrs = -LOG2E * rsv[ai][m];
 #pragma unroll
                 for (int bj = 0; bj < 2; ++bj) {
-                    float o[8];
-#pragma unroll
-                    for (int n = 0; n < 2; ++n)
-#pragma unroll
-                        for (int e = 0; e < 4; ++e) o[4 * n + e] = sigmoidf_(acc[ai][bj][m][n][e] * rs + bv[bj][n][e]);
-                    u32x4 w; w.x = cvtpk(o[0], o[1]); w.y = cvtpk(o[2], o[3]); w.z = cvtpk(o[4], o[5]); w.w = cvtpk(o[6], o[7]);
+                    const u32x2 p0 = pack4(sig_from_negl2(acc[ai][bj][m][0] * nrs + bv[bj][0])), p1 = pack4(sig_from_negl2(acc[ai][bj][m][1] * nrs + bv[bj][1]));
+                    u32x4 w; w.x = p0.x; w.y = p0.y; w.z = p1.x; w.w = p1.y;
                     *(u32x4*)(base + (size_t)r * DM + col + bj * 128) = w;
                 }
             }
@@ -356,6 +402,14 @@
     }
     __device__ __forceinline__ void operator()(const Acc& acc, const Unit& u, int wr, int wc, int fr, int fq) const {
         const int col = u.pn * 256 + wc * 32 + fq * 8;
+        u32x4 gb[2][4][2];
+#pragma unroll
+        for (int ai = 0; ai < 2; ++ai)
+#pragma unroll
+            for (int m = 0; m < 4; ++m)
+#pragma unroll
+                for (int bj = 0; bj < 2; ++bj) gb[ai][m][bj] = *(const u32x4*)(GB + (size_t)(u.pm * 256 + ai * 128 + wr * 64 + m * 16 + fr) * DM + col + bj * 128);
+        FENCE();
 #pragma unroll
         for (int ai = 0; ai < 2; ++ai)
 #pragma unroll
@@ -363,7 +417,7 @@
                 const int r = u.pm * 256 + ai * 128 + wr * 64 + m * 16 + fr;
 #pragma unroll
                 for (int bj = 0; bj < 2; ++bj) {
-                    const u32x4 b = *(const u32x4*)(GB + (size_t)r * DM + col + bj * 128);
+                    const u32x4 b = gb[ai][m][bj];
                     const f32x4 v0 = acc[ai][bj][m][0], v1 = acc[ai][bj][m][1];
                     u32x4 w; w.x = cvtpk(v0[0] * bflo(b.x), v0[1] * bfhi(b.x)); w.y = cvtpk(v0[2] * bflo(b.y), v0[3] * bfhi(b.y));
                     w.z = cvtpk(v1[0] * bflo(b.z), v1[1] * bfhi(b.z)); w.w = cvtpk(v1[2] * bflo(b.w), v1[3] * bfhi(b.w));
@@ -377,8 +431,15 @@
 struct Params { const float* in[26]; float* out; unsigned char* ws; int ph_lo, ph_hi; };
 
 __device__ __forceinline__ void transpose_item(const float* W, int ldw, int k0, int srccol0, const float* gain, bf16_t* dst, int dpitch, int drow0, int dk0, LAS float* scr, int lane) {
-#pragma unroll 8
-    for (int i = 0; i < 32; ++i) { const int kk = 2 * i + (lane >> 5); float v = W[(size_t)(k0 + kk) * ldw + srccol0 + (lane & 31)]; if (gain) v *= gain[k0 + kk]; scr[kk * 33 + (lane & 31)] = v; }
+    float tv[32];
+#pragma unroll
+    for (int i = 0; i < 32; ++i) { const int kk = 2 * i + (lane >> 5); tv[i] = W[(size_t)(k0 + kk) * ldw + srccol0 + (lane & 31)]; }
+    if (gain) {
+#pragma unroll
+        for (int i = 0; i < 32; ++i) tv[i] *= gain[k0 + 2 * i + (lane >> 5)];
+    }
+#pragma unroll
+    for (int i = 0; i < 32; ++i) { const int kk = 2 * i + (lane >> 5); scr[kk * 33 + (lane & 31)] = tv[i]; }
     asm volatile("s_waitcnt lgkmcnt(0)" ::: "memory");
     const int c = lane & 7;
 #pragma unroll
@@ -415,25 +476,34 @@
       for (int i = gw * 64 + lane; i < 8 * 128 * 128; i += NGW * 64) { const int lo = i & 31, hi = i & ~31, f = lo >> 3, e = lo & 7; const int src = hi + (e < 4 ? 4 * f + e : 16 + 4 * f + e - 4);
           const unsigned w = cvtpk(s[src], 0.f); d[i] = (bf16_t)(w & 0xffffu); } }
     { bf16_t* xb = (bf16_t*)(ws + WS_XB); float* st = (float*)(ws + WS_STA);
-      for (int m = gw; m < MT; m += NGW) {
-          const float* xr = (m < MP ? P.in[0] + (size_t)m * DM : P.in[1] + (size_t)(m - MP) * DM);
-          const f32x4* x4 = (const f32x4*)xr + lane; f32x4 v[4]; float s = 0.f;
-#pragma unroll
-          for (int j = 0; j < 4; ++j) { v[j] = x4[64 * j]; s += (v[j][0] * v[j][0] + v[j][1] * v[j][1]) + (v[j][2] * v[j][2] + v[j][3] * v[j][3]); }
-          s = wave_sum(s);
-          u32x2* o = (u32x2*)(xb + (size_t)m * DM) + lane;
-#pragma unroll
-          for (int j = 0; j < 4; ++j) { u32x2 w; w.x = cvtpk(v[j][0], v[j][1]); w.y = cvtpk(v[j][2], v[j][3]); o[64 * j] = w; }
-          if (lane == 0) st[(size_t)m * 16] = s;
+      for (int m = gw; m < MT; m += 4 * NGW) {
+          const float* xr[4]; int mr[4]; bool ok[4];
+#pragma unroll
+          for (int k = 0; k < 4; ++k) { const int mk = m + k * NGW; ok[k] = mk < MT; mr[k] = ok[k] ? mk : m; xr[k] = (mr[k] < MP ? P.in[0] + (size_t)mr[k] * DM : P.in[1] + (size_t)(mr[k] - MP) * DM); }
+          f32x4 v[4][4];
+#pragma unroll
+          for (int k = 0; k < 4; ++k)
+#pragma unroll
+              for (int j = 0; j < 4; ++j) v[k][j] = ((const f32x4*)xr[k] + lane)[64 * j];
+#pragma unroll
+          for (int k = 0; k < 4; ++k) {
+              float sq = 0.f;
+#pragma unroll
+              for (int j = 0; j < 4; ++j) sq += (v[k][j][0] * v[k][j][0] + v[k][j][1] * v[k][j][1]) + (v[k][j][2] * v[k][j][2] + v[k][j][3] * v[k][j][3]);
+              sq = wave_sum(sq);
+              if (ok[k]) {
+                  u32x2* o = (u32x2*)(xb + (size_t)mr[k] * DM) + lane;
+#pragma unroll
+                  for (int j = 0; j < 4; ++j) { u32x2 w; w.x = cvtpk(v[k][j][0], v[k][j][1]); w.y = cvtpk(v[k][j][2], v[k][j][3]); o[64 * j] = w; }
+                  if (lane < 4) { const f32x4 z = {lane == 0 ? sq : 0.f, 0.f, 0.f, 0.f}; *(f32x4*)(st + (size_t)mr[k] * 16 + 4 * lane) = z; }
+              }
+          }
       } }
 }
 
-constexpr int AT_KP = 272, AT_VP = 288;
-constexpr int AT_KB = 64 * AT_KP, AT_VB = 64 * AT_VP;
-constexpr int AT_K0 = 0, AT_V0 = 2 * AT_KB, AT_TAB = AT_V0 + 2 * AT_VB;
+constexpr int AT_TILE = 64 * 256;
+constexpr int AT_K0 = 0, AT_V0 = 3 * AT_TILE, AT_TAB = 7 * AT_TILE;
 static_assert(AT_TAB + 260 * 4 <= 131072, "attention LDS");
-
-__device__ __forceinline__ s16x4 tr_read(const LAS unsigned char* p) { return __builtin_bit_cast(s16x4, __builtin_amdgcn_ds_read_tr16_b64_v4i16((LAS s16x4*)p)); }
 
 __device__ __forceinline__ int t5_bucket(int rel) {
     int b = rel > 0 ? 16 : 0; const int n = rel < 0 ? -rel : rel;
@@ -443,104 +513,167 @@
     large = large < 15 ? large : 15;
     return b + large;
 }
-
-__device__ __forceinline__ void attn_unit(LAS unsigned char* lds, int seq, int h, int qb, bf16_t* UQ, const bf16_t* KB, const bf16_t* VB, const float* rel_bias, const float* subln, float lam, float bmax) {
-    const int tid = threadIdx.x, lane = tid & 63, w = __builtin_amdgcn_readfirstlane(tid >> 6), r16 = lane & 15, fq = lane >> 4;
-    int row0, S; if (seq < NSEQ_P) { row0 = seq * SEQ_P; S = SEQ_P; } else { row0 = MP + (seq - NSEQ_P) * SEQ_S; S = SEQ_S; }
-    const int q0 = qb * 128, NT = S / 64;
-    LAS float* tab = (LAS float*)(lds + AT_TAB);
-    if (tid < 257) tab[tid] = LOG2E * (rel_bias[t5_bucket(tid - 128) * 4 + h] - bmax);
-    bf16x8 qf[2][2];
-    { const bf16_t* qp = UQ + (size_t)(row0 + q0 + 16 * w + r16) * DM + 512 + 128 * h + 8 * fq;
+#define AT_TR(dst, addr, OFF) asm volatile("ds_read_b64_tr_b16 %0, %1 offset:%2" : "=&v"(dst) : "v"(addr), "i"(OFF))
+
+__device__ __forceinline__ void attn_pv(unsigned vaddr, const int (&vo)[8], const bf16x8 (&pf)[2][2], f32x4 (&o)[2][8], f32x4 (&ol)[2]) {
+    s16x4 r[3][4];
+#define AT_TR4(slot, d) do { const unsigned _a = vaddr + (unsigned)vo[d]; AT_TR(r[slot][0], _a, 0); AT_TR(r[slot][1], _a, 16 * 256); AT_TR(r[slot][2], _a, 32 * 256); AT_TR(r[slot][3], _a, 48 * 256); } while (0)
+    AT_TR4(0, 0); AT_TR4(1, 1);
+    { const bf16x8 ones = (bf16x8){0x3f80, 0x3f80, 0x3f80, 0x3f80, 0x3f80, 0x3f80, 0x3f80, 0x3f80};
 #pragma unroll
       for (int c = 0; c < 2; ++c)
 #pragma unroll
-          for (int kk = 0; kk < 2; ++kk) qf[c][kk] = *(const bf16x8*)(qp + 64 * c + 32 * kk); }
-    f32x4 o[2][8];
-#pragma unroll
-    for (int c = 0; c < 2; ++c)
-#pragma unroll
-        for (int d = 0; d < 8; ++d) o[c][d] = (f32x4){0.f, 0.f, 0.f, 0.f};
-    float l0 = 0.f, l1 = 0.f;
-    const int skey = tid >> 4, sch = tid & 15;
-    const bf16_t* kg = KB + (size_t)(row0 + skey) * 512 + 128 * h + 8 * sch;
-    const bf16_t* vg = VB + (size_t)(row0 + skey) * 512 + 128 * h + 8 * sch;
-    const int kdst = skey * AT_KP + sch * 16, vdst = skey * AT_VP + sch * 16;
-    u32x4 kr[2], vr[2];
-#pragma unroll
-    for (int i = 0; i < 2; ++i) { kr[i] = *(const u32x4*)(kg + (size_t)i * 32 * 512); vr[i] = *(const u32x4*)(vg + (size_t)i * 32 * 512); }
-#pragma unroll
-    for (int i = 0; i < 2; ++i) { *(LAS u32x4*)(lds + AT_K0 + kdst + i * 32 * AT_KP) = kr[i]; *(LAS u32x4*)(lds + AT_V0 + vdst + i * 32 * AT_VP) = vr[i]; }
-    __syncthreads();
-    const int qrow = q0 + 16 * w;
-    const int kfo = r16 * AT_KP + fq * 16;
-    const int vfo = (4 * fq + (r16 >> 2)) * AT_VP + (r16 & 3) * 8;
-    for (int t = 0; t < NT; ++t) {
-        const int buf = t & 1, k0 = t * 64;
-        if (t + 1 < NT) {
-#pragma unroll
-            for (int i = 0; i < 2; ++i) { kr[i] = *(const u32x4*)(kg + (size_t)((t + 1) * 64 + i * 32) * 512); vr[i] = *(const u32x4*)(vg + (size_t)((t + 1) * 64 + i * 32) * 512); }
-        }
-        const LAS unsigned char* Kb = lds + AT_K0 + buf * AT_KB + kfo;
-        const LAS unsigned char* Vb = lds + AT_V0 + buf * AT_VB + vfo;
-        f32x4 s[2][4];
-#pragma unroll
-        for (int kt = 0; kt < 4; ++kt)
-#pragma unroll
-            for (int c = 0; c < 2; ++c) {
-                f32x4 a = (f32x4){0.f, 0.f, 0.f, 0.f};
-#pragma unroll
-                for (int kk = 0; kk < 2; ++kk) { const bf16x8 kf = *(const LAS bf16x8*)(Kb + kt * 16 * AT_KP + (64 * c + 32 * kk) * 2); a = __builtin_amdgcn_mfma_f32_16x16x32_bf16(kf, qf[c][kk], a, 0, 0, 0); }
-                s[c][kt] = a;
-            }
-        const int relmax = k0 + 63 - qrow, relmin = k0 - (qrow + 15);
-        if (relmax <= -128 || relmin >= 128) {
-            const float tb = relmin >= 128 ? tab[256] : tab[0];
-#pragma unroll
-            for (int kt = 0; kt < 4; ++kt)
-#pragma unroll
-                for (int j = 0; j < 4; ++j) { s[0][kt][j] += tb; s[1][kt][j] += tb; }
-        } else {
-            const int rb = k0 + 4 * fq - (qrow + r16) + 128;
-#pragma unroll
-            for (int kt = 0; kt < 4; ++kt)
-#pragma unroll
-                for (int j = 0; j < 4; ++j) { int idx = rb + 16 * kt + j; idx = idx < 0 ? 0 : (idx > 256 ? 256 : idx); const float tb = tab[idx]; s[0][kt][j] += tb; s[1][kt][j] += tb; }
-        }
-        bf16x8 pf[2][2];
-#pragma unroll
-        for (int c = 0; c < 2; ++c) {
-            float ls = 0.f;
-#pragma unroll
-            for (int kt = 0; kt < 4; ++kt)
-#pragma unroll
-                for (int j = 0; j < 4; ++j) { const float p = fast_exp2(s[c][kt][j]); s[c][kt][j] = p; ls += p; }
-            if (c == 0) l0 += ls; else l1 += ls;
+          for (int si = 0; si < 2; ++si) ol[c] = __builtin_amdgcn_mfma_f32_16x16x32_bf16(ones, pf[c][si], ol[c], 0, 0, 0); }
+#pragma unroll
+    for (int dt = 0; dt < 8; ++dt) {
+        const int cb = dt % 3;
+        if (dt < 6) { AT_TR4((dt + 2) % 3, dt + 2); asm volatile("s_waitcnt lgkmcnt(8)" : "+v"(r[cb][0]), "+v"(r[cb][1]), "+v"(r[cb][2]), "+v"(r[cb][3])); }
+        else if (dt == 6) asm volatile("s_waitcnt lgkmcnt(4)" : "+v"(r[cb][0]), "+v"(r[cb][1]), "+v"(r[cb][2]), "+v"(r[cb][3]));
+        else asm volatile("s_waitcnt lgkmcnt(0)" : "+v"(r[cb][0]), "+v"(r[cb][1]), "+v"(r[cb][2]), "+v"(r[cb][3]));
+#pragma unroll
+        for (int si = 0; si < 2; ++si) {
+            const s16x4 lo = r[cb][2 * si], hi = r[cb][2 * si + 1];
+            const bf16x8 vf = (bf16x8){lo[0], lo[1], lo[2], lo[3], hi[0], hi[1], hi[2], hi[3]};
+            o[0][dt] = __builtin_amdgcn_mfma_f32_16x16x32_bf16(vf, pf[0][si], o[0][dt], 0, 0, 0);
+            o[1][dt] = __builtin_amdgcn_mfma_f32_16x16x32_bf16(vf, pf[1][si], o[1][dt], 0, 0, 0);
+        }
+    }
+#undef AT_TR4
+}
+
+template <bool QK, bool PV>
+__device__ __forceinline__ void attn_step(const LAS unsigned char* kbuf, unsigned vaddr, const int (&kfo)[2][2], const int (&vo)[8],
+                                          const bf16x8 (&qf)[2][2], f32x4 (&s)[2][4], bf16x8 (&pf)[2][2], f32x4 (&o)[2][8], f32x4 (&ol)[2], const f32x4 (&tbv)[4]) {
+    bf16x8 pn[2][2];
+    s16x4 r[3][4];
+#define AT_TR4(slot, d) do { const unsigned _a = vaddr + (unsigned)vo[d]; AT_TR(r[slot][0], _a, 0); AT_TR(r[slot][1], _a, 16 * 256); AT_TR(r[slot][2], _a, 32 * 256); AT_TR(r[slot][3], _a, 48 * 256); } while (0)
+    if constexpr (PV) { AT_TR4(0, 0); AT_TR4(1, 1);
+        const bf16x8 ones = (bf16x8){0x3f80, 0x3f80, 0x3f80, 0x3f80, 0x3f80, 0x3f80, 0x3f80, 0x3f80};
+#pragma unroll
+        for (int c = 0; c < 2; ++c)
+#pragma unroll
+            for (int si = 0; si < 2; ++si) ol[c] = __builtin_amdgcn_mfma_f32_16x16x32_bf16(ones, pf[c][si], ol[c], 0, 0, 0); }
+#pragma unroll
+    for (int dt = 0; dt < 8; ++dt) {
+        if constexpr (PV) {
+            const int cb = dt % 3;
+            if (dt < 6) { AT_TR4((dt + 2) % 3, dt + 2); asm volatile("s_waitcnt lgkmcnt(8)" : "+v"(r[cb][0]), "+v"(r[cb][1]), "+v"(r[cb][2]), "+v"(r[cb][3])); }
+            else if (dt == 6) asm volatile("s_waitcnt lgkmcnt(4)" : "+v"(r[cb][0]), "+v"(r[cb][1]), "+v"(r[cb][2]), "+v"(r[cb][3]));
+            else asm volatile("s_waitcnt lgkmcnt(0)" : "+v"(r[cb][0]), "+v"(r[cb][1]), "+v"(r[cb][2]), "+v"(r[cb][3]));
 #pragma unroll
             for (int si = 0; si < 2; ++si) {
-                u32x4 wv; wv.x = cvtpk(s[c][2 * si][0], s[c][2 * si][1]); wv.y = cvtpk(s[c][2 * si][2], s[c][2 * si][3]);
-                wv.z = cvtpk(s[c][2 * si + 1][0], s[c][2 * si + 1][1]); wv.w = cvtpk(s[c][2 * si + 1][2], s[c][2 * si + 1][3]);
-                pf[c][si] = __builtin_bit_cast(bf16x8, wv);
-            }
-        }
-#pragma unroll
-        for (int dt = 0; dt < 8; ++dt)
-#pragma unroll
-            for (int si = 0; si < 2; ++si) {
-                const s16x4 lo = tr_read(Vb + (32 * si) * AT_VP + dt * 32), hi = tr_read(Vb + (32 * si + 16) * AT_VP + dt * 32);
+                const s16x4 lo = r[cb][2 * si], hi = r[cb][2 * si + 1];
                 const bf16x8 vf = (bf16x8){lo[0], lo[1], lo[2], lo[3], hi[0], hi[1], hi[2], hi[3]};
                 o[0][dt] = __builtin_amdgcn_mfma_f32_16x16x32_bf16(vf, pf[0][si], o[0][dt], 0, 0, 0);
                 o[1][dt] = __builtin_amdgcn_mfma_f32_16x16x32_bf16(vf, pf[1][si], o[1][dt], 0, 0, 0);
             }
-        if (t + 1 < NT) {
-            const int nb = buf ^ 1;
-#pragma unroll
-            for (int i = 0; i < 2; ++i) { *(LAS u32x4*)(lds + AT_K0 + nb * AT_KB + kdst + i * 32 * AT_KP) = kr[i]; *(LAS u32x4*)(lds + AT_V0 + nb * AT_VB + vdst + i * 32 * AT_VP) = vr[i]; }
-        }
-        __syncthreads();
-    }
-    l0 += __shfl_xor(l0, 16); l0 += __shfl_xor(l0, 32); l1 += __shfl_xor(l1, 16); l1 += __shfl_xor(l1, 32);
-    const float i0 = 1.0f / l0, i1 = lam / l1;
+        }
+        {
+            const int c = dt >> 2, kt = dt & 3;
+#pragma unroll
+            for (int j = 0; j < 4; ++j) s[c][kt][j] = fast_exp2(s[c][kt][j]);
+            if (kt & 1) { const int si = kt >> 1;
+                u32x4 wv; wv.x = cvtpk(s[c][2 * si][0], s[c][2 * si][1]); wv.y = cvtpk(s[c][2 * si][2], s[c][2 * si][3]);
+                wv.z = cvtpk(s[c][2 * si + 1][0], s[c][2 * si + 1][1]); wv.w = cvtpk(s[c][2 * si + 1][2], s[c][2 * si + 1][3]);
+                pn[c][si] = __builtin_bit_cast(bf16x8, wv); }
+        }
+    }
+#undef AT_TR4
+#pragma unroll
+    for (int c = 0; c < 2; ++c)
+#pragma unroll
+        for (int si = 0; si < 2; ++si) pf[c][si] = pn[c][si];
+    if constexpr (QK) {
+#pragma unroll
+        for (int kt = 0; kt < 4; ++kt)
+#pragma unroll
+            for (int c = 0; c < 2; ++c) {
+                f32x4 a = tbv[kt];
+#pragma unroll
+                for (int kk = 0; kk < 2; ++kk) { const bf16x8 kf = *(const LAS bf16x8*)(kbuf + kfo[c][kk] + kt * 4096); a = __builtin_amdgcn_mfma_f32_16x16x32_bf16(kf, qf[c][kk], a, 0, 0, 0); }
+                s[c][kt] = a;
+            }
+    }
+}
+
+__device__ __forceinline__ void attn_unit(LAS unsigned char* lds, int seq, int h, int qb, bf16_t* UQ, const bf16_t* KB, const bf16_t* VB, const float* rel_bias, const float* subln, float lam, float bmax) {
+    const int tid = threadIdx.x, lane = tid & 63, w = __builtin_amdgcn_readfirstlane(tid >> 6), r16 = lane & 15, fq = lane >> 4;
+    int row0, S; if (seq < NSEQ_P) { row0 = seq * SEQ_P; S = SEQ_P; } else { row0 = MP + (seq - NSEQ_P) * SEQ_S; S = SEQ_S; }
+    const int q0 = qb * 128, NT = S / 64, tmask = NT - 1, tstart = 2 * qb;
+    const LAS unsigned char* tab = lds + AT_TAB;
+    const unsigned lds0 = (unsigned)(size_t)lds;
+    if (tid < 257) ((LAS float*)(lds + AT_TAB))[tid] = LOG2E * (rel_bias[t5_bucket(tid - 128) * 4 + h] - bmax);
+    bf16x8 qf[2][2];
+    { const bf16_t* qp = UQ + (size_t)(row0 + q0 + 16 * w + r16) * DM + 512 + 128 * h + 8 * fq;
+#pragma unroll
+      for (int c = 0; c < 2; ++c)
+#pragma unroll
+          for (int kk = 0; kk < 2; ++kk) qf[c][kk] = *(const bf16x8*)(qp + 64 * c + 32 * kk); }
+    f32x4 o[2][8];
+#pragma unroll
+    for (int c = 0; c < 2; ++c)
+#pragma unroll
+        for (int d = 0; d < 8; ++d) o[c][d] = (f32x4){0.f, 0.f, 0.f, 0.f};
+    f32x4 ol[2] = {(f32x4){0.f, 0.f, 0.f, 0.f}, (f32x4){0.f, 0.f, 0.f, 0.f}};
+    unsigned kso[2], vso[2];
+#pragma unroll
+    for (int i = 0; i < 2; ++i) { const int row = 4 * (2 * w + i) + (lane >> 4), pos = lane & 15;
+        kso[i] = (unsigned)(row * 512 + 8 * (pos ^ (row & 15))) * 2u; vso[i] = (unsigned)(row * 512 + 8 * (pos ^ (2 * (row & 7)))) * 2u; }
+    const char* kg = (const char*)(KB + (size_t)row0 * 512 + 128 * h);
+    const char* vg = (const char*)(VB + (size_t)row0 * 512 + 128 * h);
+#define AT_STAGE(gbase, so, i, ldsoff) do { const int _ii = (i) < NT ? (i) : NT - 1; const size_t _go = (size_t)((tstart + _ii) & tmask) * (64 * 1024); _Pragma("unroll") for (int _i = 0; _i < 2; ++_i) \
+        __builtin_amdgcn_global_load_lds((const unsigned*)((gbase) + _go + (so)[_i]), (LAS unsigned*)(lds + (ldsoff) + (2 * w + _i) * 1024), 16, 0, 0); } while (0)
+#define AT_BAR(N) asm volatile("s_waitcnt vmcnt(" #N ") lgkmcnt(0)\n\ts_barrier" ::: "memory")
+    AT_STAGE(kg, kso, 0, AT_K0); AT_STAGE(vg, vso, 0, AT_V0); AT_STAGE(kg, kso, 1, AT_K0 + AT_TILE); AT_STAGE(vg, vso, 1, AT_V0 + AT_TILE); AT_STAGE(kg, kso, 2, AT_K0 + 2 * AT_TILE);
+    int kfo[2][2], vo[8];
+#pragma unroll
+    for (int c = 0; c < 2; ++c)
+#pragma unroll
+        for (int kk = 0; kk < 2; ++kk) kfo[c][kk] = r16 * 256 + (((8 * c + 4 * kk + fq) ^ r16) * 16);
+    { const int rk = 4 * (fq & 1) + (r16 >> 2);
+#pragma unroll
+      for (int dt = 0; dt < 8; ++dt) vo[dt] = (4 * fq + (r16 >> 2)) * 256 + ((dt ^ rk) * 32) + (r16 & 3) * 8; }
+    const int qrow = q0 + 16 * w;
+    const int tixb = (4 * fq - (qrow + r16) + 128) * 4;
+    f32x4 s[2][4]; bf16x8 pf[2][2];
+#pragma unroll
+    for (int c = 0; c < 2; ++c)
+#pragma unroll
+        for (int si = 0; si < 2; ++si) pf[c][si] = (bf16x8){0, 0, 0, 0, 0, 0, 0, 0};
+    AT_BAR(0);
+    const float tbL = *(const LAS float*)(tab), tbR = *(const LAS float*)(tab + 1024);
+    f32x4 tbv[4];
+#define AT_TB(jt) do { const int _k0 = (jt) * 64; const int _rmax = _k0 + 63 - qrow, _rmin = _k0 - (qrow + 15); \
+        if (_rmax <= -128 || _rmin >= 128) { const float _t = _rmin >= 128 ? tbR : tbL; _Pragma("unroll") for (int _kt = 0; _kt < 4; ++_kt) tbv[_kt] = (f32x4){_t, _t, _t, _t}; } \
+        else { _Pragma("unroll") for (int _kt = 0; _kt < 4; ++_kt) _Pragma("unroll") for (int _j = 0; _j < 4; ++_j) { int _ix = tixb + 256 * (jt) + (16 * _kt + _j) * 4; _ix = _ix < 0 ? 0 : (_ix > 1024 ? 1024 : _ix); tbv[_kt][_j] = *(const LAS float*)(tab + _ix); } } } while (0)
+    AT_TB(tstart & tmask);
+#pragma unroll
+    for (int kt = 0; kt < 4; ++kt) {
+#pragma unroll
+        for (int c = 0; c < 2; ++c) {
+            f32x4 a = tbv[kt];
+#pragma unroll
+            for (int kk = 0; kk < 2; ++kk) { const bf16x8 kf = *(const LAS bf16x8*)(lds + AT_K0 + kfo[c][kk] + kt * 4096); a = __builtin_amdgcn_mfma_f32_16x16x32_bf16(kf, qf[c][kk], a, 0, 0, 0); }
+            s[c][kt] = a;
+        }
+    }
+    AT_BAR(0);
+    AT_STAGE(kg, kso, 3, AT_K0); AT_STAGE(vg, vso, 2, AT_V0 + 2 * AT_TILE);
+    AT_TB((tstart + 1) & tmask);
+    attn_step<true, false>(lds + AT_K0 + AT_TILE, 0u, kfo, vo, qf, s, pf, o, ol, tbv);
+    AT_BAR(4);
+    int k_i = AT_K0 + AT_TILE, k_n = AT_K0 + 2 * AT_TILE, k_p = AT_K0;
+    for (int i = 1; i < NT - 1; ++i) {
+        AT_STAGE(kg, kso, i + 3, k_i); AT_STAGE(vg, vso, i + 2, AT_V0 + ((i + 2) & 3) * AT_TILE);
+        AT_TB((tstart + i + 1) & tmask);
+        attn_step<true, true>(lds + k_n, lds0 + AT_V0 + ((i - 1) & 3) * AT_TILE, kfo, vo, qf, s, pf, o, ol, tbv);
+        AT_BAR(4);
+        { const int tmp = k_i; k_i = k_n; k_n = k_p; k_p = tmp; }
+    }
+    attn_step<false, true>(lds, lds0 + AT_V0 + ((NT - 2) & 3) * AT_TILE, kfo, vo, qf, s, pf, o, ol, tbv);
+    attn_pv(lds0 + AT_V0 + ((NT - 1) & 3) * AT_TILE, vo, pf, o, ol);
+#undef AT_STAGE
+    const float i0 = 1.0f / ol[0][0], i1 = lam / ol[1][0];
     float ss = 0.f;
 #pragma unroll
     for (int dt = 0; dt < 8; ++dt)
@@ -555,8 +688,12 @@
         u32x2 wv; wv.x = cvtpk(o[0][dt][0] * rs * gsl[0], o[0][dt][1] * rs * gsl[1]); wv.y = cvtpk(o[0][dt][2] * rs * gsl[2], o[0][dt][3] * rs * gsl[3]);
         *(u32x2*)(op + 16 * dt) = wv;
     }
-}
-
+    AT_BAR(0);
+#undef AT_BAR
+#undef AT_TB
+}
+
+__device__ __forceinline__ s16x4 tr_read(const LAS unsigned char* p) { return __builtin_bit_cast(s16x4, __builtin_amdgcn_ds_read_tr16_b64_v4i16((LAS s16x4*)p)); }
 constexpr int SG_P = 144, SG_TILE = 128 * SG_P;
 __device__ __forceinline__ void sgu_unit(LAS unsigned char* lds, int x, bf16_t* UQ, const bf16_t* VA, const float* stv, const float* sgn, const bf16_t* SW, const float* sgb) {
     const int tid = threadIdx.x, lane = tid & 63, w = __builtin_amdgcn_readfirstlane(tid >> 6), r16 = lane & 15, fq = lane >> 4;
@@ -596,6 +733,67 @@
             const u32x2 uv = *(const u32x2*)(up + 16 * dt);
             u32x2 wv; wv.x = cvtpk(bflo(uv.x) * (a[0] + bt), bfhi(uv.x) * (a[1] + bt)); wv.y = cvtpk(bflo(uv.y) * (a[2] + bt), bfhi(uv.y) * (a[3] + bt));
             *(u32x2*)(up + 16 * dt) = wv;
+        }
+    }
+    __syncthreads();
+}
+
+#define XB_TMO      128
+#define XB_XCNT(j)  (256  + 64 * (j))
+#define XB_XSUB(j)  (1280 + 64 * (j))
+#define XB_XGEN(j)  (2304 + 64 * (j))
+#define XB_TOP      3328
+#define XB_TOPGEN   3392
+#define XCD_BAR_WORDS 3456
+#define XB_SPIN_CAP (1u << 18)
+__device__ __forceinline__ unsigned xb_ld(unsigned* p)              { return __hip_atomic_load(p, __ATOMIC_RELAXED, __HIP_MEMORY_SCOPE_AGENT); }
+__device__ __forceinline__ unsigned xb_add(unsigned* p, unsigned v) { return __hip_atomic_fetch_add(p, v, __ATOMIC_RELAXED, __HIP_MEMORY_SCOPE_AGENT); }
+__device__ __forceinline__ unsigned xb_xcc_id() { return (unsigned)__builtin_amdgcn_s_getreg((3 << 11) | 20) & 0xFu; }
+#define XB_SPIN(cond, bar) do { unsigned _sp = 0; while (cond) { __builtin_amdgcn_s_sleep(1); \
+    if ((++_sp & 255u) == 0u) { if (xb_ld(&(bar)[XB_TMO])) break; if (_sp > XB_SPIN_CAP) { atomicAdd(&(bar)[XB_TMO], 1u); break; } } } } while (0)
+struct XcdBarrier { unsigned* bar; unsigned x; volatile LAS unsigned* st; };
+__device__ __forceinline__ XcdBarrier xcd_barrier_post(unsigned* bar, volatile LAS unsigned* st) {
+    XcdBarrier b; b.bar = bar; b.x = xb_xcc_id(); b.st = st;
+    if (threadIdx.x == 0) (void)xb_add(&bar[XB_XCNT(b.x)], 1u);
+    return b;
+}
+__device__ __forceinline__ void xcd_barrier_complete(unsigned* bar, unsigned x, unsigned& nloc, unsigned& nx) {
+    const unsigned G = gridDim.x * gridDim.y * gridDim.z;
+    unsigned sum, cnt, mine, sp = 0u;
+    for (;;) {
+        sum = 0u; cnt = 0u; mine = 0u;
+#pragma unroll
+        for (unsigned j = 0; j < 16; ++j) { const unsigned c = xb_ld(&bar[XB_XCNT(j)]); sum += c; cnt += (c > 0u) ? 1u : 0u; mine = (j == x) ? c : mine; }
+        if (sum == G) break;
+        __builtin_amdgcn_s_sleep(1);
+        if ((++sp & 255u) == 0u) { if (xb_ld(&bar[XB_TMO])) break; if (sp > XB_SPIN_CAP) { atomicAdd(&bar[XB_TMO], 1u); break; } }
+    }
+    nloc = mine > 0u ? mine : 1u; nx = cnt > 0u ? cnt : 1u;
+}
+__device__ __forceinline__ void xcd_barrier(const XcdBarrier& b) {
+    asm volatile("s_waitcnt vmcnt(0)" ::: "memory");
+    __syncthreads();
+    if (threadIdx.x == 0) {
+        unsigned* bar = b.bar;
+        __builtin_amdgcn_s_waitcnt(0);
+        unsigned nloc = b.st[0], nx = b.st[1];
+        if (nloc == 0u) { xcd_barrier_complete(bar, b.x, nloc, nx); b.st[0] = nloc; b.st[1] = nx; }
+        const unsigned old = xb_add(&bar[XB_XSUB(b.x)], 1u);
+        const unsigned gen = old / nloc;
+        if (old + 1u == (gen + 1u) * nloc) {
+            __builtin_amdgcn_fence(__ATOMIC_RELEASE, "agent");
+            asm volatile("s_waitcnt vmcnt(0)" ::: "memory");
+            const unsigned og = xb_add(&bar[XB_TOP], 1u);
+            const unsigned tg = og / nx;
+            if (og + 1u == (tg + 1u) * nx) xb_add(&bar[XB_TOPGEN], 1u);
+            else XB_SPIN(xb_ld(&bar[XB_TOPGEN]) == tg, bar);
+            __builtin_amdgcn_fence(__ATOMIC_ACQUIRE, "agent");
+            xb_add(&bar[XB_XGEN(b.x)], 1u);
+            asm volatile("s_waitcnt vmcnt(0)" ::: "memory");
+        } else {
+            XB_SPIN(xb_ld(&bar[XB_XGEN(b.x)]) == gen, bar);
+            __builtin_amdgcn_fence(__ATOMIC_ACQUIRE, "agent");
+            asm volatile("s_waitcnt vmcnt(0)" ::: "memory");
         }
     }
     __syncthreads();
@@ -611,7 +809,12 @@
     unsigned char* ws = P.ws;
     const int lo = P.ph_lo, hi = P.ph_hi;
 #define IN(k) (lo <= (k) && (k) < hi)
-#define SEAM(k) do { if (IN(k) && IN((k) + 1)) grid.sync(); } while (0)
+#define SEAM(k) do { if (IN(k) && IN((k) + 1)) { if (hi == 0x7fffffff) grid.sync(); else xcd_barrier(bar); } } while (0)
+    volatile LAS unsigned* MISC = (volatile LAS unsigned*)(lds + MISC_OFF);
+    if (tid < 16) MISC[tid] = 0u;
+    __syncthreads();
+    XcdBarrier bar; bar.bar = (unsigned*)(ws + WS_CTL); bar.x = 0; bar.st = MISC + 8;
+    if (hi - lo > 1) bar = xcd_barrier_post((unsigned*)(ws + WS_CTL), MISC + 8);
     float* STA = (float*)(ws + WS_STA); float* STV = (float*)(ws + WS_STV);
     bf16_t* XB = (bf16_t*)(ws + WS_XB); bf16_t* UQ = (bf16_t*)(ws + WS_UQ); bf16_t* ACT = (bf16_t*)(ws + WS_ACT);
 
@@ -619,12 +822,12 @@
     SEAM(0);
     if (IN(1)) {
         pg8::Gemm g{XB, (const bf16_t*)(ws + WS_W1IN), MT, 2 * DFF, DM}; pg8::StaticOrder S; S.init(MT, 2 * DFF, G, bx);
-        EpiSwiGLU E{ACT, STA, 1}; pg8::gemm_phase(lds, g, S, E);
+        EpiSwiGLU E{ACT, STA}; pg8::gemm_phase(lds, g, S, E);
     }
     SEAM(1);
     if (IN(2)) {
         pg8::Gemm g{ACT, (const bf16_t*)(ws + WS_W1OUT), MT, DM, DFF}; pg8::StaticOrder S; S.init(MT, DM, G, bx);
-        EpiRes E{P.in[0], P.in[1] - (size_t)MP * DM, P.out, XB, STA, 0.5f}; pg8::gemm_phase(lds, g, S, E);
+        EpiRes<true, false> E{nullptr, nullptr, XB, nullptr, XB, STA, 0.5f}; pg8::gemm_phase(lds, g, S, E);
     }
     SEAM(2);
     if (IN(3)) {
@@ -657,17 +860,17 @@
     SEAM(6);
     if (IN(7)) {
         pg8::Gemm g{(const bf16_t*)(ws + WS_MG), (const bf16_t*)(ws + WS_WO), MT, DM, DM}; pg8::StaticOrder S; S.init(MT, DM, G, bx);
-        EpiRes E{P.out, P.out, P.out, (bf16_t*)(ws + WS_XB2), STA, 1.0f}; pg8::gemm_phase(lds, g, S, E);
+        EpiRes<true, false> E{nullptr, nullptr, XB, nullptr, (bf16_t*)(ws + WS_XB2), STA, 1.0f}; pg8::gemm_phase(lds, g, S, E);
     }
     SEAM(7);
     if (IN(8)) {
         pg8::Gemm g{(const bf16_t*)(ws + WS_XB2), (const bf16_t*)(ws + WS_W2IN), MT, 2 * DFF, DM}; pg8::StaticOrder S; S.init(MT, 2 * DFF, G, bx);
-        EpiSwiGLU E{ACT, STA, 16}; pg8::gemm_phase(lds, g, S, E);
+        EpiSwiGLU E{ACT, STA}; pg8::gemm_phase(lds, g, S, E);
     }
     SEAM(8);
     if (IN(9)) {
         pg8::Gemm g{ACT, (const bf16_t*)(ws + WS_W2OUT), MT, DM, DFF}; pg8::StaticOrder S; S.init(MT, DM, G, bx);
-        EpiRes E{P.out, P.out, P.out, nullptr, STA, 0.5f}; pg8::gemm_phase(lds, g, S, E);
+        EpiRes<true, false> E{nullptr, nullptr, (const bf16_t*)(ws + WS_XB2), nullptr, XB, STA, 0.5f}; pg8::gemm_phase(lds, g, S, E);
     }
     SEAM(9);
     if (IN(10)) {
@@ -675,11 +878,20 @@
         f32x4 gv[4];
 #pragma unroll
         for (int j = 0; j < 4; ++j) gv[j] = ((const f32x4*)fn)[lane + 64 * j];
-        for (int m = vcu * 8 + wave; m < MT; m += G * 8) {
-            const float rs = rstd_from(STA, m, 16, 1.0f / 1024.0f);
-            f32x4* x4 = (f32x4*)(P.out + (size_t)m * DM) + lane;
-#pragma unroll
-            for (int j = 0; j < 4; ++j) x4[64 * j] = x4[64 * j] * gv[j] * rs;
+        for (int m = vcu * 8 + wave; m < MT; m += G * 16) {
+            const int m1 = m + G * 8; const bool has1 = m1 < MT; const int mb = has1 ? m1 : m;
+            const float rs0 = rstd_from(STA, m, 16, 1.0f / 1024.0f), rs1 = rstd_from(STA, mb, 16, 1.0f / 1024.0f);
+            const u32x2* s0 = (const u32x2*)(XB + (size_t)m * DM) + lane; const u32x2* s1 = (const u32x2*)(XB + (size_t)mb * DM) + lane;
+            u32x2 v0[4], v1[4];
+#pragma unroll
+            for (int j = 0; j < 4; ++j) { v0[j] = s0[64 * j]; v1[j] = s1[64 * j]; }
+            f32x4* x40 = (f32x4*)(P.out + (size_t)m * DM) + lane; f32x4* x41 = (f32x4*)(P.out + (size_t)mb * DM) + lane;
+#pragma unroll
+            for (int j = 0; j < 4; ++j) x40[64 * j] = (f32x4){bflo(v0[j].x), bfhi(v0[j].x), bflo(v0[j].y), bfhi(v0[j].y)} * gv[j] * rs0;
+            if (has1) {
+#pragma unroll
+                for (int j = 0; j < 4; ++j) x41[64 * j] = (f32x4){bflo(v1[j].x), bfhi(v1[j].x), bflo(v1[j].y), bfhi(v1[j].y)} * gv[j] * rs1;
+            }
         }
     }
 #undef IN
@@ -692,7 +904,7 @@
 extern "C" void kernel_launch(void* const* d_in, const int* in_sizes, int n_in, void* d_out, int out_size, void* d_ws, size_t ws_size, hipStream_t stream) {
     static int grid = 0;
     if (grid == 0) {
-        if (n_in != 26 || out_size != MT * DM || ws_size < WS_END) { fprintf(stderr, "kernel_launch: unexpected shapes: n_in %d out %d ws %zu (need %zu)\n", n_in, out_size, ws_size, (size_t)WS_END); grid = -1; return; }
+        if (n_in != 26 || out_size != MT * DM || ws_size < WS_CTL + CTL_BYTES) { fprintf(stderr, "kernel_launch: unexpected shapes: n_in %d out %d ws %zu (need %zu)\n", n_in, out_size, ws_size, (size_t)WS_END); grid = -1; return; }
         int dev = 0, cus = 0, per_cu = 0;
         hipGetDevice(&dev); hipDeviceGetAttribute(&cus, hipDeviceAttributeMultiprocessorCount, dev);
         if (hipFuncSetAttribute((const void*)fwd_megakernel, hipFuncAttributeMaxDynamicSharedMemorySize, LDS_BYTES) != hipSuccess) { fprintf(stderr, "kernel_launch: hipFuncSetAttribute failed\n"); grid = -1; return; }
@@ -708,6 +920,7 @@
     for (int k = 0; k < N_PHASES; ++k) { p.ph_lo = k; p.ph_hi = k + 1; hipLaunchKernelGGL(fwd_megakernel, dim3(grid), dim3(512), LDS_BYTES, stream, p); }
 #else
     p.ph_lo = 0; p.ph_hi = N_PHASES;
+    if (hipMemsetAsync((char*)d_ws + WS_CTL, 0, CTL_BYTES, stream) != hipSuccess) { fprintf(stderr, "kernel_launch: memset of the barrier words failed\n"); return; }
     void* args[] = {&p};
     hipError_t e = hipLaunchCooperativeKernel((const void*)fwd_megakernel, dim3(grid), dim3(512), args, LDS_BYTES, stream);
     if (e != hipSuccess) fprintf(stderr, "kernel_launch: cooperative launch failed: %s (grid %d)\n", hipGetErrorString(e), grid);
```

After: 2.792 ms. 18.5% less time.
